# Kernel optimization log

Measured on AMD Instinct MI355X. Metric: run time of the kernel, lower is better.

Reference implementation:

```python
"""One inference step of a 1-layer hybrid streaming encoder (parallel head groups, Hymba style).

Each layer is pre-RMSNorm. A single combined input projection produces, for the mixing width
D_MIX = D_MODEL, the q/k/v of a forgetting-attention head group (FoX, 16 heads), per-head
forget-gate logits, and the q/k/v of a stick-breaking-attention head group (16 heads). Each
group's output is RMS-normalised with its own gain, the groups are concatenated, and one output
projection writes back to the residual. It is followed by a pre-RMSNorm SwiGLU FFN, and a final
RMSNorm is applied at the end.

Inputs:
  x_prompt        (BATCH, SEQ, D_MODEL)        first frames of BATCH new streams (positions 0..SEQ-1)
  x_sample        (DEC_BATCH, DEC_SEQ, D_MODEL) next frames of DEC_BATCH running streams
  cache_fox_k     (DEPTH, DEC_BATCH, PAST_LEN, H_FOX, HEAD_DIM)
  cache_fox_v     (DEPTH, DEC_BATCH, PAST_LEN, H_FOX, HEAD_DIM)
  cache_fox_logf  (DEPTH, DEC_BATCH, PAST_LEN, H_FOX)   log forget value per cached row / head
  cache_sb_k      (DEPTH, DEC_BATCH, PAST_LEN, H_SB, HEAD_DIM)
  cache_sb_v      (DEPTH, DEC_BATCH, PAST_LEN, H_SB, HEAD_DIM)
  weights (stacked over DEPTH, except final_norm)

Returns the tuple
  (y_prompt        (BATCH, SEQ, D_MODEL),
   y_sample        (DEC_BATCH, DEC_SEQ, D_MODEL),
   new_p_fox_k     (DEPTH, BATCH, SEQ, H_FOX, HEAD_DIM),
   new_p_fox_v     (DEPTH, BATCH, SEQ, H_FOX, HEAD_DIM),
   new_p_fox_logf  (DEPTH, BATCH, SEQ, H_FOX),
   new_p_sb_k      (DEPTH, BATCH, SEQ, H_SB, HEAD_DIM),
   new_p_sb_v      (DEPTH, BATCH, SEQ, H_SB, HEAD_DIM),
   new_s_fox_k     (DEPTH, DEC_BATCH, DEC_SEQ, H_FOX, HEAD_DIM),
   new_s_fox_v     (DEPTH, DEC_BATCH, DEC_SEQ, H_FOX, HEAD_DIM),
   new_s_fox_logf  (DEPTH, DEC_BATCH, DEC_SEQ, H_FOX),
   new_s_sb_k      (DEPTH, DEC_BATCH, DEC_SEQ, H_SB, HEAD_DIM),
   new_s_sb_v      (DEPTH, DEC_BATCH, DEC_SEQ, H_SB, HEAD_DIM))
"""
import jax, jax.numpy as jnp
from jax import lax
import numpy as np

D_MODEL = 4096
BATCH = 8
SEQ = 2048
DEPTH = 1
DEC_BATCH = 16
DEC_SEQ = 32
PAST_LEN = 1024

Q_BLOCK = 128
HEAD_DIM = 128
N_HEADS = D_MODEL // HEAD_DIM
H_FOX = N_HEADS // 2
H_SB = N_HEADS - H_FOX
W_FOX = H_FOX * HEAD_DIM
W_SB = H_SB * HEAD_DIM
D_MIX = W_FOX + W_SB
D_IN = 3 * W_FOX + H_FOX + 3 * W_SB
D_FF = ((8 * D_MODEL // 3 + 255) // 256) * 256
EPS = 1e-6
NEG_INF = -1e30
FORGET_BIAS_INIT = 2.0


def _rmsnorm(x, g):
    x32 = x.astype(jnp.float32)
    y = x32 * lax.rsqrt(jnp.mean(x32 * x32, axis=-1, keepdims=True) + EPS)
    return (y * g.astype(jnp.float32)).astype(x.dtype)


def _project(h, w_in, b_forget):
    """Single combined input projection, columns partitioned among both head groups."""
    b, t = h.shape[:2]
    z = h @ w_in
    cuts = np.cumsum([W_FOX, W_FOX, W_FOX, H_FOX, W_SB, W_SB]).tolist()
    qf, kf, vf, fl, qs, ks, vs = jnp.split(z, cuts, axis=-1)
    r_fox = lambda a: a.reshape(b, t, H_FOX, HEAD_DIM)
    r_sb = lambda a: a.reshape(b, t, H_SB, HEAD_DIM)
    logf = jax.nn.log_sigmoid(fl.astype(jnp.float32) + b_forget.astype(jnp.float32))
    return r_fox(qf), r_fox(kf), r_fox(vf), logf, r_sb(qs), r_sb(ks), r_sb(vs)


def _fox_attend(q, k, v, cq, ck, qpos, kpos):
    """Forgetting attention. q (B,Tq,H,D); k,v (B,Tk,H,D); cq (B,Tq,H), ck (B,Tk,H) cumulative log-forget;
    logit[t,s] = q.k/sqrt(d) + (c_t - c_s) = q.k/sqrt(d) + sum_{s<j<=t} log f_j, causal s <= t."""
    s = jnp.einsum('bqhd,bkhd->bhqk', q, k).astype(jnp.float32) * (HEAD_DIM ** -0.5)
    cq32 = jnp.transpose(cq.astype(jnp.float32), (0, 2, 1))
    ck32 = jnp.transpose(ck.astype(jnp.float32), (0, 2, 1))
    s = s + (cq32[..., :, None] - ck32[..., None, :])
    mask = kpos[None, :] <= qpos[:, None]
    s = jnp.where(mask, s, NEG_INF)
    p = jax.nn.softmax(s, axis=-1)
    return jnp.einsum('bhqk,bkhd->bqhd', p.astype(v.dtype), v)


def _sb_attend(q, k, v, qpos, kpos):
    """Stick-breaking attention, strictly causal (s < t):
    A[t,s] = sigmoid(z_ts) * prod_{s<j<t} (1 - sigmoid(z_tj)), computed in log space."""
    z = jnp.einsum('bqhd,bkhd->bhqk', q, k).astype(jnp.float32) * (HEAD_DIM ** -0.5)
    mask = kpos[None, :] < qpos[:, None]
    log_1mb = jnp.where(mask, jax.nn.log_sigmoid(-z), 0.0)
    between = lax.cumsum(log_1mb, axis=3, reverse=True) - log_1mb
    a = jnp.where(mask, jnp.exp(jax.nn.log_sigmoid(z) + between), 0.0)
    return jnp.einsum('bhqk,bkhd->bqhd', a.astype(v.dtype), v)


def _to_blocks(a):
    """(B,T,...) -> (T//Q_BLOCK, B, Q_BLOCK, ...)"""
    b, t = a.shape[:2]
    a = a.reshape((b, t // Q_BLOCK, Q_BLOCK) + a.shape[2:])
    return jnp.moveaxis(a, 1, 0)


def _from_blocks(a):
    """(NB, B, Q_BLOCK, ...) -> (B, NB*Q_BLOCK, ...)"""
    a = jnp.moveaxis(a, 0, 1)
    return a.reshape((a.shape[0], a.shape[1] * a.shape[2]) + a.shape[3:])


def _merge_groups(o_fox, o_sb, g_fox, g_sb, w_out):
    """Per-group RMSNorm, concat over head groups, one output projection."""
    b, t = o_fox.shape[:2]
    a = _rmsnorm(o_fox.reshape(b, t, W_FOX), g_fox)
    s = _rmsnorm(o_sb.reshape(b, t, W_SB), g_sb)
    return jnp.concatenate([a, s], axis=-1) @ w_out


def _swiglu(h, w_gate, w_up, w_down):
    return (jax.nn.silu(h @ w_gate) * (h @ w_up)) @ w_down


def setup_inputs(seed: int = 0) -> dict:
    key = jax.random.key(seed)
    ks = jax.random.split(key, 20)
    f32 = jnp.float32
    nrm = lambda k, shape, scale: jax.random.normal(k, shape, f32) * scale
    cache_kv_fox = (DEPTH, DEC_BATCH, PAST_LEN, H_FOX, HEAD_DIM)
    cache_kv_sb = (DEPTH, DEC_BATCH, PAST_LEN, H_SB, HEAD_DIM)
    return {
        "x_prompt": nrm(ks[0], (BATCH, SEQ, D_MODEL), 1.0),
        "x_sample": nrm(ks[1], (DEC_BATCH, DEC_SEQ, D_MODEL), 1.0),
        "cache_fox_k": nrm(ks[2], cache_kv_fox, 1.0),
        "cache_fox_v": nrm(ks[3], cache_kv_fox, 1.0),
        "cache_fox_logf": jax.nn.log_sigmoid(FORGET_BIAS_INIT + nrm(ks[4], (DEPTH, DEC_BATCH, PAST_LEN, H_FOX), 1.0)),
        "cache_sb_k": nrm(ks[5], cache_kv_sb, 1.0),
        "cache_sb_v": nrm(ks[6], cache_kv_sb, 1.0),
        "attn_norm": 1.0 + nrm(ks[7], (DEPTH, D_MODEL), 0.01),
        "w_in": nrm(ks[8], (DEPTH, D_MODEL, D_IN), D_MODEL ** -0.5),
        "b_forget": FORGET_BIAS_INIT + nrm(ks[9], (DEPTH, H_FOX), 0.1),
        "out_norm_fox": 1.0 + nrm(ks[10], (DEPTH, W_FOX), 0.01),
        "out_norm_sb": 1.0 + nrm(ks[11], (DEPTH, W_SB), 0.01),
        "w_out": nrm(ks[12], (DEPTH, D_MIX, D_MODEL), D_MIX ** -0.5),
        "ffn_norm": 1.0 + nrm(ks[13], (DEPTH, D_MODEL), 0.01),
        "w_gate": nrm(ks[14], (DEPTH, D_MODEL, D_FF), D_MODEL ** -0.5),
        "w_up": nrm(ks[15], (DEPTH, D_MODEL, D_FF), D_MODEL ** -0.5),
        "w_down": nrm(ks[16], (DEPTH, D_FF, D_MODEL), D_FF ** -0.5),
        "final_norm": 1.0 + nrm(ks[17], (D_MODEL,), 0.01),
    }


def reference(x_prompt, x_sample, cache_fox_k, cache_fox_v, cache_fox_logf, cache_sb_k, cache_sb_v,
              attn_norm, w_in, b_forget, out_norm_fox, out_norm_sb, w_out,
              ffn_norm, w_gate, w_up, w_down, final_norm):
    xp, xs = x_prompt, x_sample
    t_p = xp.shape[1]
    t_s = xs.shape[1]
    past = cache_fox_k.shape[2]
    pos_p = jnp.arange(t_p, dtype=jnp.int32)
    pos_all = jnp.arange(past + t_s, dtype=jnp.int32)
    pos_q_s = past + jnp.arange(t_s, dtype=jnp.int32)

    p_fk, p_fv, p_fl, p_sk, p_sv = [], [], [], [], []
    s_fk, s_fv, s_fl, s_sk, s_sv = [], [], [], [], []
    for l in range(DEPTH):
        hp = _rmsnorm(xp, attn_norm[l])
        qf, kf, vf, lf, qsb, ksb, vsb = _project(hp, w_in[l], b_forget[l])
        cf = jnp.cumsum(lf, axis=1)
        o_fox = _from_blocks(lax.map(
            lambda blk: _fox_attend(blk[0], kf, vf, blk[1], cf, blk[2], pos_p),
            (_to_blocks(qf), _to_blocks(cf), pos_p.reshape(-1, Q_BLOCK))))
        o_sb = _from_blocks(lax.map(
            lambda blk: _sb_attend(blk[0], ksb, vsb, blk[1], pos_p),
            (_to_blocks(qsb), pos_p.reshape(-1, Q_BLOCK))))
        xp = xp + _merge_groups(o_fox, o_sb, out_norm_fox[l], out_norm_sb[l], w_out[l])
        xp = xp + _swiglu(_rmsnorm(xp, ffn_norm[l]), w_gate[l], w_up[l], w_down[l])
        p_fk.append(kf); p_fv.append(vf); p_fl.append(lf); p_sk.append(ksb); p_sv.append(vsb)

        hs = _rmsnorm(xs, attn_norm[l])
        qf2, kf2, vf2, lf2, qsb2, ksb2, vsb2 = _project(hs, w_in[l], b_forget[l])
        kf_all = jnp.concatenate([cache_fox_k[l], kf2], axis=1)
        vf_all = jnp.concatenate([cache_fox_v[l], vf2], axis=1)
        cf_all = jnp.cumsum(jnp.concatenate([cache_fox_logf[l].astype(jnp.float32), lf2], axis=1), axis=1)
        ksb_all = jnp.concatenate([cache_sb_k[l], ksb2], axis=1)
        vsb_all = jnp.concatenate([cache_sb_v[l], vsb2], axis=1)
        o_fox2 = _fox_attend(qf2, kf_all, vf_all, cf_all[:, past:], cf_all, pos_q_s, pos_all)
        o_sb2 = _sb_attend(qsb2, ksb_all, vsb_all, pos_q_s, pos_all)
        xs = xs + _merge_groups(o_fox2, o_sb2, out_norm_fox[l], out_norm_sb[l], w_out[l])
        xs = xs + _swiglu(_rmsnorm(xs, ffn_norm[l]), w_gate[l], w_up[l], w_down[l])
        s_fk.append(kf2); s_fv.append(vf2); s_fl.append(lf2); s_sk.append(ksb2); s_sv.append(vsb2)

    y_prompt = _rmsnorm(xp, final_norm)
    y_sample = _rmsnorm(xs, final_norm)
    return (y_prompt, y_sample,
            jnp.stack(p_fk), jnp.stack(p_fv), jnp.stack(p_fl), jnp.stack(p_sk), jnp.stack(p_sv),
            jnp.stack(s_fk), jnp.stack(s_fv), jnp.stack(s_fl), jnp.stack(s_sk), jnp.stack(s_sv))
```

## Files before the change

kernel.hip:

```cpp
#include <hip/hip_runtime.h>
#include <cstdio>
#include <cstdint>

#ifndef MK_N_LAUNCHES
#define MK_N_LAUNCHES 1
#endif

#define GAS __attribute__((address_space(1)))
#define LAS __attribute__((address_space(3)))
typedef unsigned short bf16;
typedef unsigned v4u __attribute__((ext_vector_type(4)));
typedef unsigned v2u __attribute__((ext_vector_type(2)));
typedef float f32x4 __attribute__((ext_vector_type(4)));
typedef float f32x16 __attribute__((ext_vector_type(16)));
typedef short bf16x8 __attribute__((ext_vector_type(8)));
typedef short s16x4 __attribute__((ext_vector_type(4)));
typedef GAS unsigned gu32;

constexpr int DM = 4096, NB = 8, SEQ = 2048, DB = 16, DS = 32, PAST = 1024, HD = 128, NHG = 16;
constexpr int WG = NHG * HD;
constexpr int DFF = 11008;
constexpr int MP = NB * SEQ, MS = DB * DS, MT = MP + MS;
constexpr int DIN = 3 * WG + NHG + 3 * WG;
constexpr int NIN = 6 * WG + 256;
constexpr int TKS = PAST + DS;
constexpr int KVROWS = MP + DB * TKS;
constexpr float EPS = 1e-6f;
constexpr float LOG2E = 1.4426950408889634f;
constexpr float QSCALE = 0.08838834764831845f * LOG2E;

constexpr size_t O_YP = 0, O_YS = O_YP + (size_t)MP * DM;
constexpr size_t O_PFK = O_YS + (size_t)MS * DM, O_PFV = O_PFK + (size_t)MP * WG, O_PFL = O_PFV + (size_t)MP * WG;
constexpr size_t O_PSK = O_PFL + (size_t)MP * NHG, O_PSV = O_PSK + (size_t)MP * WG;
constexpr size_t O_SFK = O_PSV + (size_t)MP * WG, O_SFV = O_SFK + (size_t)MS * WG, O_SFL = O_SFV + (size_t)MS * WG;
constexpr size_t O_SSK = O_SFL + (size_t)MS * NHG, O_SSV = O_SSK + (size_t)MS * WG, O_END = O_SSV + (size_t)MS * WG;

constexpr size_t MiB = 1u << 20;
constexpr size_t WS_CTL = 0, CTL_ZERO_BYTES = 1 * MiB;
constexpr size_t WS_WIN = 2 * MiB;
constexpr size_t WS_WOUT = 100 * MiB;
constexpr size_t WS_WGU = 132 * MiB;
constexpr size_t WS_WDN = 304 * MiB;
constexpr size_t WS_XN = 390 * MiB;
constexpr size_t WS_QO = 522 * MiB;
constexpr size_t WS_KV = 654 * MiB, KV_STRIDE = 130 * MiB;
constexpr size_t WS_ACT = 654 * MiB;
constexpr size_t WS_END = 1174 * MiB;
static_assert((size_t)NIN * DM * 2 == 98 * MiB && (size_t)2 * DFF * DM * 2 == 172 * MiB && (size_t)DM * DFF * 2 == 86 * MiB && (size_t)MT * DM * 2 == 132 * MiB && (size_t)KVROWS * WG * 2 == KV_STRIDE, "ws map");
static_assert(WS_ACT + (size_t)MT * DFF * 2 <= WS_END && WS_KV + 4 * KV_STRIDE == WS_END, "ws map");
constexpr int CW_TMO = 0, CW_CODE = 1, CW_BAR = 4096, CW_SSQ = 16384;
static_assert((CW_SSQ + MT) * 4 <= (int)CTL_ZERO_BYTES, "ctl");

constexpr int NWAVES = 8;
constexpr int RING_OFF = 0, RING_BYTES = 131072;
constexpr int LDSCTL_OFF = RING_BYTES, MISC_OFF = LDSCTL_OFF + 320;
constexpr int LDS_BYTES = 147456;

#define RLX_AGENT __ATOMIC_RELAXED, __HIP_MEMORY_SCOPE_AGENT
#define LDS_WAIT() asm volatile("s_waitcnt lgkmcnt(0)" ::: "memory")
#define VM_WAIT() asm volatile("s_waitcnt vmcnt(0)" ::: "memory")

__device__ __forceinline__ unsigned cvt_pk_bf16(float lo, float hi) { unsigned r; asm volatile("v_cvt_pk_bf16_f32 %0, %1, %2" : "=v"(r) : "v"(lo), "v"(hi)); return r; }

namespace pg8 {
#define PG8_LAS __attribute__((address_space(3)))
typedef unsigned short bf16_t;
constexpr int BM = 256, BK = 64, HALF = 128, HTB = HALF * BK * 2, STAGE_BYTES = 8 * HTB, NXCD = 8, WGM = 8;
__host__ __device__ __forceinline__ int lds_byte(int r, int c) { const int st = (r >> 4) * 2 + (c >> 5), rr = r & 15, cc = c & 31, ob = rr * 64 + cc * 2; return st * 1024 + (ob ^ (((ob >> 9) & 1) << 5)); }
__host__ __device__ __forceinline__ void stage_rc(int b, int& R, int& C) { const int st = b / 1024, sb = b % 1024, swz = sb ^ (((sb >> 9) & 1) << 5); R = (st >> 1) * 16 + swz / 64; C = (st & 1) * 32 + (swz % 64) / 2; }
__host__ __device__ __forceinline__ int perm32(int rho) { const int n = rho >> 4, i = rho & 15; return 8 * (i >> 2) + 4 * n + (i & 3); }
struct Unit { int pm, pn; };
struct Gemm { const bf16_t* A; const bf16_t* Bt; int M, N, K; };
struct StaticOrder {
    int nM, nN, nwg, G, c;
    __host__ __device__ void init(int M, int N, int G_, int c_) { nM = M / BM; nN = N / BM; nwg = nM * nN; G = G_; c = c_; }
    __host__ __device__ bool next(int i, Unit& u) const {
        const long L = (long)i * G + c; if (L >= nwg) return false;
        int wgid = (int)L; { const int q = nwg / NXCD, r = nwg % NXCD, xcd = wgid % NXCD, off = wgid / NXCD; wgid = (xcd < r ? xcd * (q + 1) : r * (q + 1) + (xcd - r) * q) + off; }
        const int nig = WGM * nN, gid = wgid / nig, fm = gid * WGM, gsz = (nM - fm) < WGM ? (nM - fm) : WGM;
        u.pm = fm + ((wgid % nig) % gsz); u.pn = (wgid % nig) / gsz; return true;
    }
    __device__ __forceinline__ void a_ready(const Unit&) const {}
    __device__ __forceinline__ void done(const Unit&) const {}
};
template <class Epi, class Sched, bool ALIGN_EPI = false, bool SP2 = false>
__device__ __forceinline__ void gemm_phase(PG8_LAS unsigned char* lds, const Gemm g, const Sched& S, const Epi& E) {
    const int tid = threadIdx.x, wid = __builtin_amdgcn_readfirstlane(tid >> 6), lane = tid & 63, wr = wid >> 2, wc = wid & 3, fr = lane & 15, fq = lane >> 4;
    const int K = g.K, nt = K / BK;
    unsigned voffA[2], voffB[2];
#pragma unroll
    for (int i = 0; i < 2; ++i) { int R, C; stage_rc(tid * 16 + i * 8192, R, C); const int Rb = Epi::PERM ? ((R & ~31) + perm32(R & 31)) : R;
        voffA[i] = (unsigned)(R * K + C) * 2u; voffB[i] = (unsigned)(Rb * K + C) * 2u; }
    const size_t kstep = (size_t)(BK * 2);
    const size_t hstep = (size_t)HALF * K * 2;
    const size_t tstep = 2 * hstep;
    const unsigned ldsw = (unsigned)wid * 1024u;
    const int aoff = lds_byte(wr * 64 + fr, fq * 8), boff = lds_byte(wc * 32 + fr, fq * 8);
#define PG8_SA(b, h) (((b) * 2 + (h)) * HTB)
#define PG8_SB(b, h) ((4 + (b) * 2 + (h)) * HTB)
#define PG8_STAGE(bufoff, gbase, voff) do { _Pragma("unroll") for (int _i = 0; _i < 2; ++_i) \
        __builtin_amdgcn_global_load_lds((const unsigned*)((const char*)(gbase) + (voff)[_i]), (PG8_LAS unsigned*)(lds + (bufoff) + ldsw + _i * 8192), 16, 0, 0); } while (0)
#define PG8_LDA(dst, b, h) do { _Pragma("unroll") for (int m = 0; m < 4; ++m) _Pragma("unroll") for (int k = 0; k < 2; ++k) dst[m][k] = *(const PG8_LAS bf16x8*)(lds + PG8_SA(b, h) + aoff + m * 2048 + k * 1024); } while (0)
#define PG8_LDB(dst, b, h) do { _Pragma("unroll") for (int n = 0; n < 2; ++n) _Pragma("unroll") for (int k = 0; k < 2; ++k) dst[n][k] = *(const PG8_LAS bf16x8*)(lds + PG8_SB(b, h) + boff + n * 2048 + k * 1024); } while (0)
#define PG8_MMA(ai, bj, At, Bt) do { __builtin_amdgcn_s_setprio(1); _Pragma("unroll") for (int m = 0; m < 4; ++m) _Pragma("unroll") for (int n = 0; n < 2; ++n) _Pragma("unroll") for (int k = 0; k < 2; ++k) \
        acc[ai][bj][m][n] = __builtin_amdgcn_mfma_f32_16x16x32_bf16(Bt[n][k], At[m][k], acc[ai][bj][m][n], 0, 0, 0); __builtin_amdgcn_s_setprio(0); } while (0)
#define PG8_WAIT_V(n) asm volatile("s_waitcnt vmcnt(" #n ")" ::: "memory")
#define PG8_WAIT_L(n) asm volatile("s_waitcnt lgkmcnt(" #n ")" ::: "memory")
#define PG8_BAR __builtin_amdgcn_s_barrier()
#define PG8_SCHED __builtin_amdgcn_sched_barrier(0)
    Unit cur, nxt; int ui = 0;
    if (!S.next(0, cur)) return;
    f32x4 acc[2][2][4][2];
#pragma unroll
    for (int a = 0; a < 2; ++a)
#pragma unroll
        for (int b = 0; b < 2; ++b)
#pragma unroll
            for (int m = 0; m < 4; ++m)
#pragma unroll
                for (int n = 0; n < 2; ++n) acc[a][b][m][n] = (f32x4){0.f, 0.f, 0.f, 0.f};
    bf16x8 At[4][2], B0[2][2], B1[2][2];
    const char* cA = (const char*)g.A + (size_t)cur.pm * tstep; const char* cB = (const char*)g.Bt + (size_t)cur.pn * tstep;
    S.a_ready(cur);
    if constexpr (SP2) {
        PG8_STAGE(PG8_SB(0, 0), cB, voffB); PG8_STAGE(PG8_SB(0, 1), cB + hstep, voffB); PG8_STAGE(PG8_SA(0, 0), cA, voffA); PG8_STAGE(PG8_SA(0, 1), cA + hstep, voffA);
        if (wr == 1) PG8_BAR;
        PG8_WAIT_V(2); PG8_BAR;
        PG8_STAGE(PG8_SB(1, 0), cB + kstep, voffB); PG8_STAGE(PG8_SA(1, 0), cA + kstep, voffA); PG8_STAGE(PG8_SB(1, 1), cB + hstep + kstep, voffB);
        PG8_WAIT_V(6); PG8_BAR;
    } else {
        PG8_STAGE(PG8_SB(0, 0), cB, voffB); PG8_STAGE(PG8_SA(0, 0), cA, voffA); PG8_STAGE(PG8_SB(0, 1), cB + hstep, voffB); PG8_STAGE(PG8_SA(0, 1), cA + hstep, voffA);
        if (wr == 1) PG8_BAR;
        PG8_WAIT_V(4); PG8_BAR;
        PG8_STAGE(PG8_SB(1, 0), cB + kstep, voffB); PG8_STAGE(PG8_SA(1, 0), cA + kstep, voffA); PG8_STAGE(PG8_SB(1, 1), cB + hstep + kstep, voffB);
        PG8_WAIT_V(6); PG8_BAR;
    }
    for (;;) {
        const bool has_next = S.next(ui + 1, nxt);
        const char* nA = has_next ? (const char*)g.A + (size_t)nxt.pm * tstep : cA; const char* nB = has_next ? (const char*)g.Bt + (size_t)nxt.pn * tstep : cB;
        for (int t = 0; t < nt; t += 2) {
            const bool last = (t == nt - 2);
            const char* a1 = cA + (size_t)(t + 1) * kstep;
            const char* a2 = last ? nA : cA + (size_t)(t + 2) * kstep; const char* b2 = last ? nB : cB + (size_t)(t + 2) * kstep;
            const char* a3 = a2 + kstep; const char* b3 = b2 + kstep;
            if (last && has_next) S.a_ready(nxt);
            if constexpr (SP2) {
            PG8_LDB(B0, 0, 0); PG8_LDB(B1, 0, 1); PG8_SCHED; PG8_LDA(At, 0, 0); PG8_STAGE(PG8_SA(1, 1), a1 + hstep, voffA);
            PG8_WAIT_V(8); PG8_WAIT_L(0); PG8_BAR; PG8_MMA(0, 0, At, B0); PG8_MMA(0, 1, At, B1); PG8_BAR; PG8_SCHED;
            PG8_LDA(At, 0, 1); PG8_STAGE(PG8_SB(0, 0), b2, voffB); PG8_STAGE(PG8_SB(0, 1), b2 + hstep, voffB); PG8_STAGE(PG8_SA(0, 0), a2, voffA);
            PG8_WAIT_V(8); PG8_WAIT_L(0); PG8_BAR; PG8_MMA(1, 0, At, B0); PG8_MMA(1, 1, At, B1); PG8_BAR; PG8_SCHED;
            PG8_LDB(B0, 1, 0); PG8_LDB(B1, 1, 1); PG8_SCHED; PG8_LDA(At, 1, 0); PG8_STAGE(PG8_SA(0, 1), a2 + hstep, voffA);
            PG8_WAIT_V(8); PG8_WAIT_L(0); PG8_BAR; PG8_MMA(0, 0, At, B0); PG8_MMA(0, 1, At, B1); PG8_BAR; PG8_SCHED;
            PG8_LDA(At, 1, 1); PG8_STAGE(PG8_SB(1, 0), b3, voffB); PG8_STAGE(PG8_SB(1, 1), b3 + hstep, voffB); PG8_STAGE(PG8_SA(1, 0), a3, voffA);
            PG8_WAIT_V(8); PG8_WAIT_L(0); PG8_BAR; PG8_MMA(1, 0, At, B0); PG8_MMA(1, 1, At, B1); PG8_BAR; PG8_SCHED;
            } else {
            PG8_LDB(B0, 0, 0); PG8_SCHED; PG8_LDA(At, 0, 0); PG8_STAGE(PG8_SA(1, 1), a1 + hstep, voffA);
            PG8_WAIT_L(8); PG8_BAR; PG8_WAIT_L(0); PG8_MMA(0, 0, At, B0); PG8_BAR; PG8_SCHED;
            PG8_LDB(B1, 0, 1); PG8_STAGE(PG8_SB(0, 0), b2, voffB);
            PG8_BAR; PG8_WAIT_L(0); PG8_MMA(0, 1, At, B1); PG8_BAR;
            PG8_LDA(At, 0, 1); PG8_STAGE(PG8_SA(0, 0), a2, voffA);
            PG8_BAR; PG8_WAIT_L(0); PG8_MMA(1, 0, At, B0); PG8_BAR; PG8_SCHED;
            PG8_STAGE(PG8_SB(0, 1), b2 + hstep, voffB);
            PG8_WAIT_V(6); PG8_BAR; PG8_MMA(1, 1, At, B1); PG8_BAR;
            PG8_LDB(B0, 1, 0); PG8_SCHED; PG8_LDA(At, 1, 0); PG8_STAGE(PG8_SA(0, 1), a2 + hstep, voffA);
            PG8_WAIT_L(8); PG8_BAR; PG8_WAIT_L(0); PG8_MMA(0, 0, At, B0); PG8_BAR; PG8_SCHED;
            PG8_LDB(B1, 1, 1); PG8_STAGE(PG8_SB(1, 0), b3, voffB);
            PG8_BAR; PG8_WAIT_L(0); PG8_MMA(0, 1, At, B1); PG8_BAR;
            PG8_LDA(At, 1, 1); PG8_STAGE(PG8_SA(1, 0), a3, voffA);
            PG8_BAR; PG8_WAIT_L(0); PG8_MMA(1, 0, At, B0); PG8_BAR; PG8_SCHED;
            PG8_STAGE(PG8_SB(1, 1), b3 + hstep, voffB);
            PG8_WAIT_V(6); PG8_BAR; PG8_MMA(1, 1, At, B1); PG8_BAR;
            }
        }
        if constexpr (ALIGN_EPI) { if (wr == 0) PG8_BAR; }
        E(acc, cur, wr, wc, fr, fq); S.done(cur);
        if (!has_next) break;
#pragma unroll
        for (int a = 0; a < 2; ++a)
#pragma unroll
            for (int b = 0; b < 2; ++b)
#pragma unroll
                for (int m = 0; m < 4; ++m)
#pragma unroll
                    for (int n = 0; n < 2; ++n) acc[a][b][m][n] = (f32x4){0.f, 0.f, 0.f, 0.f};
        cur = nxt; cA = nA; cB = nB; ++ui;
        if constexpr (ALIGN_EPI) { if (wr == 1) PG8_BAR; }
    }
    PG8_WAIT_V(0);
    if constexpr (!ALIGN_EPI) { if (wr == 0) PG8_BAR; }
    PG8_BAR;
#undef PG8_SA
#undef PG8_SB
#undef PG8_STAGE
#undef PG8_LDA
#undef PG8_LDB
#undef PG8_MMA
#undef PG8_WAIT_V
#undef PG8_WAIT_L
#undef PG8_BAR
#undef PG8_SCHED
}

__device__ __forceinline__ float log_sigmoid_f(float x) { return -(fmaxf(-x, 0.f) + log1pf(expf(-fabsf(x)))); }
struct EpiIn {
    static constexpr bool PERM = true;
    bf16_t* QO; bf16_t* KV; float* out; const float* bfg;
    __device__ __forceinline__ void operator()(const f32x4 (&acc)[2][2][4][2], const Unit& u, int wr, int wc, int fr, int fq) const {
        const int seg = u.pn >> 3;
        const int row0 = u.pm * BM + wr * 64 + fr;
        const int cseg = (u.pn & 7) * BM + wc * 32 + 8 * fq;
        const bool prompt = u.pm < (MP / BM);
        if (seg == 6) {
            if (wc == 0 && fq < 2) {
                const f32x4 b0 = *(const f32x4*)(bfg + 8 * fq), b1 = *(const f32x4*)(bfg + 8 * fq + 4);
#pragma unroll
                for (int ai = 0; ai < 2; ++ai)
#pragma unroll
                    for (int m = 0; m < 4; ++m) { const int row = row0 + ai * HALF + m * 16;
                        float* dst = prompt ? out + O_PFL + (size_t)row * NHG + 8 * fq : out + O_SFL + (size_t)(row - MP) * NHG + 8 * fq;
                        const f32x4 v0 = acc[ai][0][m][0] + b0, v1 = acc[ai][0][m][1] + b1; f32x4 r0, r1;
#pragma unroll
                        for (int j = 0; j < 4; ++j) { r0[j] = log_sigmoid_f(v0[j]); r1[j] = log_sigmoid_f(v1[j]); }
                        *(f32x4*)dst = r0; *(f32x4*)(dst + 4) = r1; }
            }
        } else if (seg == 0 || seg == 3) {
            bf16_t* base = QO + (seg == 3 ? WG : 0) + cseg;
#pragma unroll
            for (int ai = 0; ai < 2; ++ai)
#pragma unroll
                for (int m = 0; m < 4; ++m) { bf16_t* rowp = base + (size_t)(row0 + ai * HALF + m * 16) * DM;
#pragma unroll
                    for (int bj = 0; bj < 2; ++bj) { const f32x4 v0 = acc[ai][bj][m][0] * QSCALE, v1 = acc[ai][bj][m][1] * QSCALE;
                        v4u w; w.x = cvt_pk_bf16(v0[0], v0[1]); w.y = cvt_pk_bf16(v0[2], v0[3]); w.z = cvt_pk_bf16(v1[0], v1[1]); w.w = cvt_pk_bf16(v1[2], v1[3]);
                        *(v4u*)(rowp + bj * HALF) = w; } }
        } else {
            const int kvi = (seg == 1) ? 0 : (seg == 2) ? 1 : (seg == 4) ? 2 : 3;
            bf16_t* kvb = KV + (size_t)kvi * (KV_STRIDE / 2) + cseg;
            float* ob = out + (prompt ? O_PFK + (size_t)kvi * ((size_t)MP * WG) + (kvi >= 2 ? (size_t)MP * NHG : 0)
                                      : O_SFK + (size_t)kvi * ((size_t)MS * WG) + (kvi >= 2 ? (size_t)MS * NHG : 0)) + cseg;
#pragma unroll
            for (int ai = 0; ai < 2; ++ai)
#pragma unroll
                for (int m = 0; m < 4; ++m) { const int row = row0 + ai * HALF + m * 16; const int rs = row - MP;
                    const int kvrow = prompt ? row : MP + (rs >> 5) * TKS + PAST + (rs & 31);
                    const int orow = prompt ? row : rs;
                    bf16_t* rowp = kvb + (size_t)kvrow * WG; float* op = ob + (size_t)orow * WG;
#pragma unroll
                    for (int bj = 0; bj < 2; ++bj) { const f32x4 v0 = acc[ai][bj][m][0], v1 = acc[ai][bj][m][1];
                        v4u w; w.x = cvt_pk_bf16(v0[0], v0[1]); w.y = cvt_pk_bf16(v0[2], v0[3]); w.z = cvt_pk_bf16(v1[0], v1[1]); w.w = cvt_pk_bf16(v1[2], v1[3]);
                        *(v4u*)(rowp + bj * HALF) = w; if (!prompt) { *(f32x4*)(op + bj * HALF) = v0; *(f32x4*)(op + bj * HALF + 4) = v1; } } }
        }
    }
};
struct EpiX2 {
    static constexpr bool PERM = true;
    const float* rp; const float* rs; bf16_t* X2; float* ssq;
    __device__ __forceinline__ void operator()(const f32x4 (&acc)[2][2][4][2], const Unit& u, int wr, int wc, int fr, int fq) const {
        const int row0 = u.pm * BM + wr * 64 + fr, col0 = u.pn * BM + wc * 32 + 8 * fq;
        const bool prompt = u.pm < (MP / BM);
#pragma unroll
        for (int ai = 0; ai < 2; ++ai)
#pragma unroll
            for (int m = 0; m < 4; ++m) { const int row = row0 + ai * HALF + m * 16;
                const float* rr = (prompt ? rp + (size_t)row * DM : rs + (size_t)(row - MP) * DM) + col0; bf16_t* op = X2 + (size_t)row * DM + col0;
                f32x4 rv[2][2];
#pragma unroll
                for (int bj = 0; bj < 2; ++bj)
#pragma unroll
                    for (int n = 0; n < 2; ++n) rv[bj][n] = *(const f32x4*)(rr + bj * HALF + n * 4);
                float s = 0.f;
#pragma unroll
                for (int bj = 0; bj < 2; ++bj) { const f32x4 v0 = acc[ai][bj][m][0] + rv[bj][0], v1 = acc[ai][bj][m][1] + rv[bj][1];
                    s += (v0[0] * v0[0] + v0[1] * v0[1]) + (v0[2] * v0[2] + v0[3] * v0[3]) + (v1[0] * v1[0] + v1[1] * v1[1]) + (v1[2] * v1[2] + v1[3] * v1[3]);
                    v4u w; w.x = cvt_pk_bf16(v0[0], v0[1]); w.y = cvt_pk_bf16(v0[2], v0[3]); w.z = cvt_pk_bf16(v1[0], v1[1]); w.w = cvt_pk_bf16(v1[2], v1[3]);
                    *(v4u*)(op + bj * HALF) = w; }
                s += __shfl_xor(s, 16); s += __shfl_xor(s, 32);
                if (fq == 0) __hip_atomic_fetch_add(ssq + row, s, __ATOMIC_RELAXED, __HIP_MEMORY_SCOPE_AGENT); }
    }
};
struct EpiDown {
    static constexpr bool PERM = true;
    const bf16_t* X2; float* out;
    __device__ __forceinline__ void operator()(const f32x4 (&acc)[2][2][4][2], const Unit& u, int wr, int wc, int fr, int fq) const {
        const int row0 = u.pm * BM + wr * 64 + fr, col0 = u.pn * BM + wc * 32 + 8 * fq;
#pragma unroll
        for (int ai = 0; ai < 2; ++ai)
#pragma unroll
            for (int m = 0; m < 4; ++m) { const size_t off = (size_t)(row0 + ai * HALF + m * 16) * DM + col0;
                v4u xv[2];
#pragma unroll
                for (int bj = 0; bj < 2; ++bj) xv[bj] = *(const v4u*)(X2 + off + bj * HALF);
#pragma unroll
                for (int bj = 0; bj < 2; ++bj) { const v4u x = xv[bj];
                    const f32x4 r0 = {__uint_as_float(x.x << 16), __uint_as_float(x.x & 0xffff0000u), __uint_as_float(x.y << 16), __uint_as_float(x.y & 0xffff0000u)};
                    const f32x4 r1 = {__uint_as_float(x.z << 16), __uint_as_float(x.z & 0xffff0000u), __uint_as_float(x.w << 16), __uint_as_float(x.w & 0xffff0000u)};
                    *(f32x4*)(out + off + bj * HALF) = acc[ai][bj][m][0] + r0; *(f32x4*)(out + off + bj * HALF + 4) = acc[ai][bj][m][1] + r1; } }
    }
};
struct EpiGlu {
    static constexpr bool PERM = true;
    bf16_t* ACT; const float* ssq;
    __device__ __forceinline__ void operator()(const f32x4 (&acc)[2][2][4][2], const Unit& u, int wr, int wc, int fr, int fq) const {
        const int row0 = u.pm * BM + wr * 64 + fr, col0 = u.pn * HALF + wc * 32 + 8 * fq;
#pragma unroll
        for (int ai = 0; ai < 2; ++ai)
#pragma unroll
            for (int m = 0; m < 4; ++m) { const int row = row0 + ai * HALF + m * 16; bf16_t* rowp = ACT + (size_t)row * DFF + col0; float r[8];
                const float rstd = rsqrtf(ssq[row] * (1.f / DM) + EPS);
#pragma unroll
                for (int n = 0; n < 2; ++n)
#pragma unroll
                    for (int j = 0; j < 4; ++j) { const float g = acc[ai][0][m][n][j] * rstd, up = acc[ai][1][m][n][j] * rstd;
                        r[n * 4 + j] = g * __builtin_amdgcn_rcpf(1.0f + __builtin_amdgcn_exp2f(-g * LOG2E)) * up; }
                v4u w; w.x = cvt_pk_bf16(r[0], r[1]); w.y = cvt_pk_bf16(r[2], r[3]); w.z = cvt_pk_bf16(r[4], r[5]); w.w = cvt_pk_bf16(r[6], r[7]);
                *(v4u*)rowp = w; }
    }
};
}

namespace att {
constexpr int SHM_V = 16384, SHM_K = 16384;
constexpr int OFF_V = 0, OFF_K = 2 * SHM_V, OFF_WS = 4 * 16384, OFF_U = OFF_WS + NWAVES * 256, OFF_SCAN = OFF_U + (2048 + 64) * 4, ATT_LDS = OFF_SCAN + 64;
static_assert(ATT_LDS <= RING_BYTES, "attention LDS");
#define KSWZ(row, colB) ((row) * 256 + ((colB) ^ (((row) & 7) << 4)))
#define SBAR() __builtin_amdgcn_sched_barrier(0)
__device__ __forceinline__ int slot32(int k) { return (k & 3) | (((k >> 2) & 3) << 3) | (((k >> 4) & 1) << 2); }
__device__ __forceinline__ int v_st(int k, int c) { const int kk = (k & ~0xC) | ((k & 4) << 1) | ((k & 8) >> 1); return ((kk >> 3) * 4 + (c >> 5)) * 512 + ((kk & 7) * 32 + (c & 31)) * 2; }
__device__ __forceinline__ int v_rd_base(int lane) { return ((lane & 3) << 3) | (((lane >> 2) & 3) << 6) | (((lane >> 4) & 1) << 5) | (((lane >> 5) & 1) << 8); }
constexpr int v_rd_off(int d0, int ks, int half) { return d0 * 512 + ks * 4096 + half * 2048; }
__device__ __forceinline__ int crow(int r, int hi) { return (r & 3) + 8 * (r >> 2) + 4 * hi; }
__device__ __forceinline__ float partner(float x, int hi) { auto rr = __builtin_amdgcn_permlane32_swap(__float_as_uint(x), __float_as_uint(x), false, false); return __uint_as_float(hi ? rr[0] : rr[1]); }

__device__ __forceinline__ void qkt(f32x16& p0, f32x16& p1, LAS const unsigned char* Kt, int r32, int hi, const bf16x8* qr) {
    p0 = f32x16{}; p1 = f32x16{};
    LAS const unsigned char* kb[4];
#pragma unroll
    for (int dd = 0; dd < 4; ++dd) kb[dd] = Kt + KSWZ(r32, (dd * 16 + hi * 8) * 2);
#pragma unroll
    for (int d0 = 0; d0 < 8; ++d0) { LAS const unsigned char* a = kb[d0 & 3] + (d0 >> 2) * 128;
        const bf16x8 b0 = *(LAS const bf16x8*)a;
        const bf16x8 b1 = *(LAS const bf16x8*)(a + 32 * 256);
        p0 = __builtin_amdgcn_mfma_f32_32x32x16_bf16(b0, qr[d0], p0, 0, 0, 0);
        p1 = __builtin_amdgcn_mfma_f32_32x32x16_bf16(b1, qr[d0], p1, 0, 0, 0); }
}
__device__ __forceinline__ void pv_tile(f32x16* o, int vb0, bf16x8 pa0, bf16x8 pa1, bf16x8 pa2, bf16x8 pa3) {
#define TRRD(dst, off) asm volatile("ds_read_b64_tr_b16 %0, %1 offset:%2" : "=&v"(dst) : "v"(vb0), "i"(off) : "memory")
#define PV_D0(d0) do { s16x4 l0, l1, l2, l3, h0, h1, h2, h3; constexpr int b_ = v_rd_off(d0, 0, 0); \
        TRRD(l0, b_); TRRD(h0, b_ + 2048); TRRD(l1, b_ + 4096); TRRD(h1, b_ + 6144); TRRD(l2, b_ + 8192); TRRD(h2, b_ + 10240); TRRD(l3, b_ + 12288); TRRD(h3, b_ + 14336); \
        asm volatile("s_waitcnt lgkmcnt(0)" ::: "memory"); SBAR(); \
        o[d0] = __builtin_amdgcn_mfma_f32_32x32x16_bf16(pa0, (bf16x8){l0[0], l0[1], l0[2], l0[3], h0[0], h0[1], h0[2], h0[3]}, o[d0], 0, 0, 0); \
        o[d0] = __builtin_amdgcn_mfma_f32_32x32x16_bf16(pa1, (bf16x8){l1[0], l1[1], l1[2], l1[3], h1[0], h1[1], h1[2], h1[3]}, o[d0], 0, 0, 0); \
        o[d0] = __builtin_amdgcn_mfma_f32_32x32x16_bf16(pa2, (bf16x8){l2[0], l2[1], l2[2], l2[3], h2[0], h2[1], h2[2], h2[3]}, o[d0], 0, 0, 0); \
        o[d0] = __builtin_amdgcn_mfma_f32_32x32x16_bf16(pa3, (bf16x8){l3[0], l3[1], l3[2], l3[3], h3[0], h3[1], h3[2], h3[3]}, o[d0], 0, 0, 0); } while (0)
    PV_D0(0); PV_D0(1); PV_D0(2); PV_D0(3);
#undef PV_D0
#undef TRRD
}
#define PK4(P, B_, OUT) do { unsigned a0 = cvt_pk_bf16(P[B_+0], P[B_+1]), a1 = cvt_pk_bf16(P[B_+2], P[B_+3]); \
        unsigned b0 = cvt_pk_bf16(P[B_+4], P[B_+5]), b1 = cvt_pk_bf16(P[B_+6], P[B_+7]); \
        auto r0 = __builtin_amdgcn_permlane32_swap(a0, b0, false, false); auto r1 = __builtin_amdgcn_permlane32_swap(a1, b1, false, false); \
        v4u w = {r0[0], r1[0], r0[1], r1[1]}; OUT = __builtin_bit_cast(bf16x8, w); } while (0)

template <class F> __device__ __forceinline__ void scan_u(LAS float* U, LAS float* scan, int n, F lf) {
    const int tid = threadIdx.x, lane = tid & 63, wid = tid >> 6, t0 = 4 * tid;
    float v0 = t0 < n ? lf(t0) : 0.f, v1 = t0 + 1 < n ? lf(t0 + 1) : 0.f, v2 = t0 + 2 < n ? lf(t0 + 2) : 0.f, v3 = t0 + 3 < n ? lf(t0 + 3) : 0.f;
    v1 += v0; v2 += v1; v3 += v2;
    float x = v3;
#pragma unroll
    for (int o = 1; o < 64; o <<= 1) { const float y = __shfl_up(x, o); if (lane >= o) x += y; }
    if (lane == 63) scan[wid] = x;
    __syncthreads();
    float pre = x - v3;
    for (int w = 0; w < wid; ++w) pre += scan[w];
    f32x4 r = {-(v0 + pre) * LOG2E, -(v1 + pre) * LOG2E, -(v2 + pre) * LOG2E, -(v3 + pre) * LOG2E};
    *(LAS f32x4*)(U + t0) = r;
    __syncthreads();
}

__device__ __forceinline__ int islot(int rho) { return (rho & 0x23) | (((rho >> 3) & 3) << 2) | (((rho >> 2) & 1) << 4); }
template <int MODE>
__device__ __forceinline__ void attn_unit(LAS unsigned char* lds, const bf16* Q, const bf16* K, const bf16* V, bf16* O, int P0, int Tk, int nact) {
    const int tid = threadIdx.x, wid = __builtin_amdgcn_readfirstlane(tid >> 6), lane = tid & 63, r32 = lane & 31, hi = lane >> 5;
    const bool active = wid < nact;
    const int nrows = 32 * nact;
    const int NT = (P0 + nrows + 63) >> 6;
    LAS unsigned char* V_lds = lds + OFF_V; LAS unsigned char* K_lds = lds + OFF_K;
    LAS float* wsf = (LAS float*)(lds + OFF_WS) + wid * 64; LAS float* li_l = wsf; LAS float* al_l = wsf + 32;
    LAS const float* U = (LAS const float*)(lds + OFF_U);
    int kkey[2], kcol[2], vkey[2], vcol[2];
#pragma unroll
    for (int i = 0; i < 2; ++i) {
        const int q = wid * 2 + i;
        { const int rho = q * 4 + (lane >> 4), cpos = lane & 15; kkey[i] = islot(rho); kcol[i] = (cpos ^ (rho & 7)) * 8; }
        { const int sub = q * 2 + (lane >> 5), kk = (sub >> 2) * 8 + ((lane & 31) >> 2), ks = (kk & ~0xC) | ((kk & 4) << 1) | ((kk & 8) >> 1); vkey[i] = islot(ks); vcol[i] = (sub & 3) * 32 + (lane & 3) * 8; }
    }
    const int vb0 = (int)(size_t)V_lds + v_rd_base(lane);
    const int qlo = P0 + wid * 32, tq = qlo + r32;
    bf16x8 qr[8];
    if (active) {
#pragma unroll
        for (int d0 = 0; d0 < 8; ++d0) qr[d0] = *(const bf16x8*)(Q + (size_t)(wid * 32 + r32) * DM + d0 * 16 + hi * 8);
    } else {
#pragma unroll
        for (int d0 = 0; d0 < 8; ++d0) qr[d0] = bf16x8{};
    }
#define TILE_OF(t) (MODE == 0 ? (t) : NT - 1 - (t))
#define STAGE(j, bf) do { _Pragma("unroll") for (int _i = 0; _i < 2; ++_i) { \
        int kk_ = (j) * 64 + kkey[_i]; kk_ = kk_ < Tk ? kk_ : Tk - 1; int vk_ = (j) * 64 + vkey[_i]; vk_ = vk_ < Tk ? vk_ : Tk - 1; \
        __builtin_amdgcn_global_load_lds((const unsigned*)(K + (size_t)kk_ * WG + kcol[_i]), (LAS unsigned*)(K_lds + (bf) * SHM_K + (wid * 2 + _i) * 1024), 16, 0, 0); \
        __builtin_amdgcn_global_load_lds((const unsigned*)(V + (size_t)vk_ * WG + vcol[_i]), (LAS unsigned*)(V_lds + (bf) * SHM_V + (wid * 2 + _i) * 1024), 16, 0, 0); } } while (0)
    STAGE(TILE_OF(0), 0); VM_WAIT();
    __syncthreads();
    float m_reg = -1e30f, l_reg = 0.f, carry = 0.f;
    f32x16 o[4] = {};
    for (int t = 0; t < NT; ++t) {
        const int j = TILE_OF(t), kb = j * 64, bufo = (t & 1) * SHM_K;
        if (t + 1 < NT) STAGE(TILE_OF(t + 1), (t + 1) & 1);
        if (active && kb <= qlo + 31) {
            f32x16 p0, p1;
            qkt(p0, p1, K_lds + bufo, r32, hi, qr);
            bf16x8 pa0, pa1, pa2, pa3;
            const int dq = tq - kb - 16 * hi;
            const bool need_mask = kb + 63 >= qlo;
            if (MODE == 0) {
                LAS const f32x4* up0 = (LAS const f32x4*)(U + kb + 16 * hi); LAS const f32x4* up1 = (LAS const f32x4*)(U + kb + 32 + 16 * hi);
#pragma unroll
                for (int g = 0; g < 4; ++g) { const f32x4 a = up0[g], b = up1[g];
#pragma unroll
                    for (int jj = 0; jj < 4; ++jj) { p0[4 * g + jj] += a[jj]; p1[4 * g + jj] += b[jj]; } }
                if (need_mask) { const float NEG = -__builtin_inff();
#pragma unroll
                    for (int r = 0; r < 16; ++r) { if (r > dq) p0[r] = NEG; if (r + 32 > dq) p1[r] = NEG; } }
                float pmax = p0[0];
#pragma unroll
                for (int r = 1; r < 16; ++r) pmax = fmaxf(pmax, p0[r]);
#pragma unroll
                for (int r = 0; r < 16; ++r) pmax = fmaxf(pmax, p1[r]);
                pmax = fmaxf(pmax, partner(pmax, hi));
                const float mn = fmaxf(m_reg, pmax);
                const float alpha = __builtin_amdgcn_exp2f(m_reg - mn);
                m_reg = mn;
                float ps = 0.f;
#pragma unroll
                for (int r = 0; r < 16; ++r) { p0[r] = __builtin_amdgcn_exp2f(p0[r] - mn); p1[r] = __builtin_amdgcn_exp2f(p1[r] - mn); ps += p0[r] + p1[r]; }
                ps += partner(ps, hi);
                l_reg = l_reg * alpha + ps;
                if (hi == 0) al_l[r32] = alpha;
                LDS_WAIT();
#pragma unroll
                for (int g = 0; g < 4; ++g) { const f32x4 a = *(LAS const f32x4*)(al_l + 8 * g + 4 * hi);
#pragma unroll
                    for (int jj = 0; jj < 4; ++jj)
#pragma unroll
                        for (int d_ = 0; d_ < 4; ++d_) o[d_][4 * g + jj] *= a[jj]; }
            } else {
                f32x16 l1;
#pragma unroll
                for (int r = 0; r < 16; ++r) l1[r] = -(fmaxf(p1[r], 0.f) + __builtin_amdgcn_logf(1.0f + __builtin_amdgcn_exp2f(-fabsf(p1[r]))));
                if (need_mask) {
#pragma unroll
                    for (int r = 0; r < 16; ++r) if (r + 32 >= dq) l1[r] = 0.f; }
#pragma unroll
                for (int r = 14; r >= 0; --r) l1[r] += l1[r + 1];
                const float T1 = l1[0], oT1 = partner(T1, hi);
                const float off1 = carry + (hi ? 0.f : oT1);
#pragma unroll
                for (int r = 0; r < 16; ++r) p1[r] = __builtin_amdgcn_exp2f(p1[r] + l1[r] + off1);
                if (need_mask) {
#pragma unroll
                    for (int r = 0; r < 16; ++r) if (r + 32 >= dq) p1[r] = 0.f; }
                f32x16 l0;
#pragma unroll
                for (int r = 0; r < 16; ++r) l0[r] = -(fmaxf(p0[r], 0.f) + __builtin_amdgcn_logf(1.0f + __builtin_amdgcn_exp2f(-fabsf(p0[r]))));
                if (need_mask) {
#pragma unroll
                    for (int r = 0; r < 16; ++r) if (r >= dq) l0[r] = 0.f; }
#pragma unroll
                for (int r = 14; r >= 0; --r) l0[r] += l0[r + 1];
                const float T0 = l0[0], oT0 = partner(T0, hi);
                const float off0 = carry + T1 + oT1 + (hi ? 0.f : oT0);
                carry += (T0 + oT0) + (T1 + oT1);
#pragma unroll
                for (int r = 0; r < 16; ++r) p0[r] = __builtin_amdgcn_exp2f(p0[r] + l0[r] + off0);
                if (need_mask) {
#pragma unroll
                    for (int r = 0; r < 16; ++r) if (r >= dq) p0[r] = 0.f; }
            }
            PK4(p0, 0, pa0); PK4(p0, 8, pa1); PK4(p1, 0, pa2); PK4(p1, 8, pa3);
            pv_tile(o, vb0 + bufo, pa0, pa1, pa2, pa3);
        }
        VM_WAIT();
        __syncthreads();
    }
    if (active) {
        if (MODE == 0) {
            if (hi == 0) li_l[r32] = 1.0f / l_reg;
            LDS_WAIT();
#pragma unroll
            for (int g = 0; g < 4; ++g) { const f32x4 a = *(LAS const f32x4*)(li_l + 8 * g + 4 * hi);
#pragma unroll
                for (int jj = 0; jj < 4; ++jj)
#pragma unroll
                    for (int d_ = 0; d_ < 4; ++d_) o[d_][4 * g + jj] *= a[jj]; }
        }
        bf16* Ow = O + (size_t)(wid * 32) * DM;
#pragma unroll
        for (int r = 0; r < 16; ++r) { const int orow = crow(r, hi);
#pragma unroll
            for (int d0 = 0; d0 < 4; ++d0) { const float v = o[d0][r]; const float vn = __shfl_xor(v, 1);
                if ((r32 & 1) == 0) *(unsigned*)(Ow + (size_t)orow * DM + d0 * 32 + r32) = cvt_pk_bf16(v, vn); } }
    }
    __syncthreads();
#undef TILE_OF
#undef STAGE
}
#undef PK4
}

#define XB_TMO      128
#define XB_XCNT(j)  (256  + 64 * (j))
#define XB_XSUB(j)  (1280 + 64 * (j))
#define XB_XGEN(j)  (2304 + 64 * (j))
#define XB_TOP      3328
#define XB_TOPGEN   3392
#define XCD_BAR_WORDS 3456
#define XB_SPIN_CAP (1u << 18)
__device__ __forceinline__ unsigned xb_ld(unsigned* p)              { return __hip_atomic_load(p, __ATOMIC_RELAXED, __HIP_MEMORY_SCOPE_AGENT); }
__device__ __forceinline__ unsigned xb_add(unsigned* p, unsigned v) { return __hip_atomic_fetch_add(p, v, __ATOMIC_RELAXED, __HIP_MEMORY_SCOPE_AGENT); }
__device__ __forceinline__ unsigned xb_xcc_id() { return (unsigned)__builtin_amdgcn_s_getreg((3 << 11) | 20) & 0xFu; }
#define XB_SPIN(cond, bar) do { unsigned _sp = 0; while (cond) { __builtin_amdgcn_s_sleep(1); \
    if ((++_sp & 255u) == 0u) { if (xb_ld(&(bar)[XB_TMO])) break; if (_sp > XB_SPIN_CAP) { atomicAdd(&(bar)[XB_TMO], 1u); break; } } } } while (0)
struct XcdBarrier { unsigned* bar; unsigned x; volatile LAS unsigned* st; };
__device__ __forceinline__ XcdBarrier xcd_barrier_post(unsigned* bar, volatile LAS unsigned* st) {
    XcdBarrier b; b.bar = bar; b.x = xb_xcc_id(); b.st = st;
    if (threadIdx.x == 0) (void)xb_add(&bar[XB_XCNT(b.x)], 1u);
    return b;
}
__device__ __forceinline__ void xcd_barrier_complete(unsigned* bar, unsigned x, unsigned& nloc, unsigned& nx) {
    const unsigned G = gridDim.x * gridDim.y * gridDim.z;
    unsigned sum, cnt, mine, sp = 0u;
    for (;;) {
        sum = 0u; cnt = 0u; mine = 0u;
#pragma unroll
        for (unsigned j = 0; j < 16; ++j) { const unsigned c = xb_ld(&bar[XB_XCNT(j)]); sum += c; cnt += (c > 0u) ? 1u : 0u; mine = (j == x) ? c : mine; }
        if (sum == G) break;
        __builtin_amdgcn_s_sleep(1);
        if ((++sp & 255u) == 0u) { if (xb_ld(&bar[XB_TMO])) break; if (sp > XB_SPIN_CAP) { atomicAdd(&bar[XB_TMO], 1u); break; } }
    }
    nloc = mine > 0u ? mine : 1u; nx = cnt > 0u ? cnt : 1u;
}
__device__ __forceinline__ void xcd_barrier(const XcdBarrier& b) {
    asm volatile("s_waitcnt vmcnt(0)" ::: "memory");
    __syncthreads();
    if (threadIdx.x == 0) {
        unsigned* bar = b.bar;
        __builtin_amdgcn_s_waitcnt(0);
        unsigned nloc = b.st[0], nx = b.st[1];
        if (nloc == 0u) { xcd_barrier_complete(bar, b.x, nloc, nx); b.st[0] = nloc; b.st[1] = nx; }
        const unsigned old = xb_add(&bar[XB_XSUB(b.x)], 1u);
        const unsigned gen = old / nloc;
        if (old + 1u == (gen + 1u) * nloc) {
            __builtin_amdgcn_fence(__ATOMIC_RELEASE, "agent");
            asm volatile("s_waitcnt vmcnt(0)" ::: "memory");
            const unsigned og = xb_add(&bar[XB_TOP], 1u);
            const unsigned tg = og / nx;
            if (og + 1u == (tg + 1u) * nx) xb_add(&bar[XB_TOPGEN], 1u);
            else XB_SPIN(xb_ld(&bar[XB_TOPGEN]) == tg, bar);
            __builtin_amdgcn_fence(__ATOMIC_ACQUIRE, "agent");
            xb_add(&bar[XB_XGEN(b.x)], 1u);
            asm volatile("s_waitcnt vmcnt(0)" ::: "memory");
        } else {
            XB_SPIN(xb_ld(&bar[XB_XGEN(b.x)]) == gen, bar);
            __builtin_amdgcn_fence(__ATOMIC_ACQUIRE, "agent");
            asm volatile("s_waitcnt vmcnt(0)" ::: "memory");
        }
    }
    __syncthreads();
}

struct Args { const float* in[18]; float* out; unsigned char* ws; int ph_lo, ph_hi; };

__device__ __forceinline__ float wave_sum(float v) {
#pragma unroll
    for (int o = 1; o < 64; o <<= 1) v += __shfl_xor(v, o);
    return v;
}
__device__ __forceinline__ void tr_item(const float* W, int ldw, int K, int k0, int nsrc0, int ncols, bf16* WT, int drow0, LAS float* scr, int lane, const float* ksc = nullptr) {
    const int c = lane & 31;
#pragma unroll 8
    for (int i = 0; i < 32; ++i) { const int kk = 2 * i + (lane >> 5); float w = (c < ncols) ? W[(size_t)(k0 + kk) * ldw + nsrc0 + c] : 0.f; if (ksc) w *= ksc[k0 + kk]; scr[kk * 33 + c] = w; }
    LDS_WAIT(); asm volatile("" ::: "memory");
    const int c8 = lane & 7;
#pragma unroll
    for (int j = 0; j < 4; ++j) { const int n = (lane >> 3) + 8 * j; const LAS float* s = scr + (8 * c8) * 33 + n;
        v4u o; o.x = cvt_pk_bf16(s[0 * 33], s[1 * 33]); o.y = cvt_pk_bf16(s[2 * 33], s[3 * 33]); o.z = cvt_pk_bf16(s[4 * 33], s[5 * 33]); o.w = cvt_pk_bf16(s[6 * 33], s[7 * 33]);
        if (n < ncols) *(GAS v4u*)(WT + (size_t)(drow0 + n) * K + k0 + 8 * c8) = o; }
    LDS_WAIT(); asm volatile("" ::: "memory");
}
__device__ __forceinline__ void rms_row_bf16(const float* xrow, const float* g, bf16* orow, int lane) {
    const f32x4* xr = (const f32x4*)xrow + lane; const f32x4* gr = (const f32x4*)g + lane;
    f32x4 v[16]; float s = 0.f;
#pragma unroll
    for (int j = 0; j < 16; ++j) { v[j] = xr[64 * j]; s += (v[j].x * v[j].x + v[j].y * v[j].y) + (v[j].z * v[j].z + v[j].w * v[j].w); }
    const float rstd = rsqrtf(wave_sum(s) * (1.f / DM) + EPS);
    v2u* o8 = (v2u*)orow + lane;
#pragma unroll
    for (int j = 0; j < 16; ++j) { const f32x4 gg = gr[64 * j]; v2u w; w.x = cvt_pk_bf16(v[j].x * rstd * gg.x, v[j].y * rstd * gg.y); w.y = cvt_pk_bf16(v[j].z * rstd * gg.z, v[j].w * rstd * gg.w); o8[64 * j] = w; }
}
__device__ __forceinline__ float bf_lo(unsigned w) { return __uint_as_float(w << 16); }
__device__ __forceinline__ float bf_hi(unsigned w) { return __uint_as_float(w & 0xffff0000u); }

__global__ void __launch_bounds__(NWAVES * 64, 2) fwd_kernel(Args args) {
    extern __shared__ __attribute__((aligned(16))) unsigned char lds_raw[];
    LAS unsigned char* lds = (LAS unsigned char*)lds_raw;
    volatile LAS unsigned* MISC = (volatile LAS unsigned*)(lds + MISC_OFF);
    const int tid = threadIdx.x, lane = tid & 63, wave = __builtin_amdgcn_readfirstlane(tid >> 6);
    const int G = gridDim.x; const int bx = blockIdx.x; const int vcu = (G % 8 == 0) ? (bx % 8) * (G / 8) + bx / 8 : bx;
    unsigned char* ws = args.ws; float* out = args.out;
    gu32* ctl = (gu32*)(ws + WS_CTL);
    const float* x_prompt = args.in[0]; const float* x_sample = args.in[1];
    const float* cache_fk = args.in[2]; const float* cache_fv = args.in[3]; const float* cache_fl = args.in[4]; const float* cache_sk = args.in[5]; const float* cache_sv = args.in[6];
    const float* g_attn = args.in[7]; const float* w_in = args.in[8]; const float* b_forget = args.in[9]; const float* g_of = args.in[10]; const float* g_os = args.in[11];
    const float* w_out = args.in[12]; const float* g_ffn = args.in[13]; const float* w_gate = args.in[14]; const float* w_up = args.in[15]; const float* w_down = args.in[16]; const float* g_final = args.in[17];
    bf16* Win_t = (bf16*)(ws + WS_WIN); bf16* Wout_t = (bf16*)(ws + WS_WOUT); bf16* Wgu_t = (bf16*)(ws + WS_WGU); bf16* Wdn_t = (bf16*)(ws + WS_WDN);
    bf16* XN = (bf16*)(ws + WS_XN); bf16* QO = (bf16*)(ws + WS_QO); bf16* KVB = (bf16*)(ws + WS_KV); bf16* ACT = (bf16*)(ws + WS_ACT);

    for (int u = tid; u < (LDS_BYTES - LDSCTL_OFF) / 4; u += NWAVES * 64) ((LAS unsigned*)(lds + LDSCTL_OFF))[u] = 0u;
    __syncthreads();
    XcdBarrier bar; bar.bar = (unsigned*)(ctl + CW_BAR); bar.x = 0; bar.st = nullptr;
    if (MK_N_LAUNCHES == 1) bar = xcd_barrier_post((unsigned*)(ctl + CW_BAR), MISC + 8);
    const int lo = args.ph_lo, hi_ph = args.ph_hi;
#ifndef PH_MASK
#define PH_MASK 0x1ff
#endif
#define IN(k) (((PH_MASK >> (k)) & 1) && lo <= (k) && (k) < hi_ph)
#define BOTH(k) (IN(k) && IN((k) + 1))
#define GRID_BAR() do { if (MK_N_LAUNCHES == 1) xcd_barrier(bar); } while (0)
    const int gw = vcu * NWAVES + wave, NGW = G * NWAVES;

    if (IN(0)) {
        LAS float* scr = (LAS float*)(lds + RING_OFF + wave * 16384);
        constexpr int KB4 = DM / 64;
        constexpr int I_INA = KB4 * (3 * WG / 32), I_INB = I_INA, I_FL = KB4, I_OUT = KB4 * (DM / 32), I_G = KB4 * (DFF / 32), I_U = I_G, I_D = (DFF / 64) * (DM / 32);
        constexpr int NITEMS = I_INA + I_INB + I_FL + I_OUT + I_G + I_U + I_D;
        for (int it = gw; it < NITEMS; it += NGW) {
            int r = it;
            if (r < I_INA) { const int kb = r / 192, nb = r % 192; tr_item(w_in, DIN, DM, 64 * kb, 32 * nb, 32, Win_t, 32 * nb, scr, lane); continue; } r -= I_INA;
            if (r < I_INB) { const int kb = r / 192, nb = r % 192; tr_item(w_in, DIN, DM, 64 * kb, 3 * WG + NHG + 32 * nb, 32, Win_t, 3 * WG + 32 * nb, scr, lane); continue; } r -= I_INB;
            if (r < I_FL) { tr_item(w_in, DIN, DM, 64 * r, 3 * WG, 16, Win_t, 6 * WG, scr, lane); continue; } r -= I_FL;
            if (r < I_OUT) { const int kb = r / 128, nb = r % 128; tr_item(w_out, DM, DM, 64 * kb, 32 * nb, 32, Wout_t, 32 * nb, scr, lane); continue; } r -= I_OUT;
            if (r < I_G) { const int kb = r / 344, nb = r % 344; const int n0 = 32 * nb; tr_item(w_gate, DFF, DM, 64 * kb, n0, 32, Wgu_t, (n0 >> 7) * 256 + (n0 & 127), scr, lane, g_ffn); continue; } r -= I_G;
            if (r < I_U) { const int kb = r / 344, nb = r % 344; const int n0 = 32 * nb; tr_item(w_up, DFF, DM, 64 * kb, n0, 32, Wgu_t, (n0 >> 7) * 256 + 128 + (n0 & 127), scr, lane, g_ffn); continue; } r -= I_U;
            { const int kb = r / 128, nb = r % 128; tr_item(w_down, DM, DFF, 64 * kb, 32 * nb, 32, Wdn_t, 32 * nb, scr, lane); }
        }
        for (int i = gw * 64 + lane; i < 240 * DM / 8; i += NGW * 64) *(v4u*)(Win_t + (size_t)(6 * WG + 16) * DM + (size_t)i * 8) = (v4u){0u, 0u, 0u, 0u};
        for (int m = gw; m < MT; m += NGW) rms_row_bf16(m < MP ? x_prompt + (size_t)m * DM : x_sample + (size_t)(m - MP) * DM, g_attn, XN + (size_t)m * DM, lane);
        for (int it = gw; it < 4 * DB * PAST; it += NGW) { const int kvi = it / (DB * PAST), rr = it % (DB * PAST), b = rr / PAST, t = rr % PAST;
            const float* src = (kvi == 0 ? cache_fk : kvi == 1 ? cache_fv : kvi == 2 ? cache_sk : cache_sv) + (size_t)rr * WG;
            bf16* dst = KVB + (size_t)kvi * (KV_STRIDE / 2) + (size_t)(MP + b * TKS + t) * WG;
#pragma unroll
            for (int j = 0; j < 8; ++j) { const f32x4 v = ((const f32x4*)src)[lane + 64 * j]; v2u w; w.x = cvt_pk_bf16(v.x, v.y); w.y = cvt_pk_bf16(v.z, v.w); ((v2u*)dst)[lane + 64 * j] = w; } }
        if (BOTH(0)) GRID_BAR();
    }

    if (IN(1)) {
        pg8::Gemm g{XN, Win_t, MT, NIN, DM}; pg8::StaticOrder S; S.init(MT, NIN, G, bx);
        pg8::EpiIn E{QO, KVB, out, b_forget};
        pg8::gemm_phase<pg8::EpiIn, pg8::StaticOrder, true, true>(lds + RING_OFF, g, S, E);
        if (BOTH(1)) GRID_BAR();
    }

    if (IN(2)) {
        LAS float* U = (LAS float*)(lds + att::OFF_U); LAS float* scn = (LAS float*)(lds + att::OFF_SCAN);
        constexpr int N_ITEMS = 512 + 512 + 256 + 256;
        for (int it = vcu; it < N_ITEMS; it += G) {
            if (it < 1024) {
                const int mode = it >> 9, r = it & 511, bh = r >> 2, pi = r & 3, b = bh >> 4, h = bh & 15;
                const bf16* Kp = KVB + (size_t)(mode * 2) * (KV_STRIDE / 2) + (size_t)(b * SEQ) * WG + h * HD;
                const bf16* Vp = Kp + (KV_STRIDE / 2);
                bf16* Qp = QO + (size_t)(b * SEQ) * DM + mode * WG + h * HD;
                if (mode == 0) {
                    const float* lf = out + O_PFL + (size_t)(b * SEQ) * NHG + h;
                    att::scan_u(U, scn, SEQ, [&](int t) { return lf[(size_t)t * NHG]; });
                }
#pragma unroll 1
                for (int pass = 0; pass < 2; ++pass) { const int qb = pass ? 7 - pi : pi; bf16* Qb = Qp + (size_t)(qb * 256) * DM;
#ifndef NO_FOX
                    if (mode == 0) att::attn_unit<0>(lds + RING_OFF, Qb, Kp, Vp, Qb, qb * 256, SEQ, 8);
#endif
#ifndef NO_SB
                    if (mode == 1) att::attn_unit<1>(lds + RING_OFF, Qb, Kp, Vp, Qb, qb * 256, SEQ, 8);
#endif
 }
            } else {
                const int r = it - 1024, mode = r >> 8, bh = r & 255, b = bh >> 4, h = bh & 15;
                const bf16* Kp = KVB + (size_t)(mode * 2) * (KV_STRIDE / 2) + (size_t)(MP + b * TKS) * WG + h * HD;
                const bf16* Vp = Kp + (KV_STRIDE / 2);
                bf16* Qb = QO + (size_t)(MP + b * DS) * DM + mode * WG + h * HD;
                if (mode == 0) {
                    const float* lfc = cache_fl + (size_t)(b * PAST) * NHG + h; const float* lfn = out + O_SFL + (size_t)(b * DS) * NHG + h;
                    att::scan_u(U, scn, TKS, [&](int t) { return t < PAST ? lfc[(size_t)t * NHG] : lfn[(size_t)(t - PAST) * NHG]; });
#ifndef NO_FOX
                    att::attn_unit<0>(lds + RING_OFF, Qb, Kp, Vp, Qb, PAST, TKS, 1);
#endif
                } else {
#ifndef NO_SB
                    att::attn_unit<1>(lds + RING_OFF, Qb, Kp, Vp, Qb, PAST, TKS, 1);
#endif
                }
            }
        }
        if (BOTH(2)) GRID_BAR();
    }

    if (IN(3)) {
        for (int m = gw; m < MT; m += NGW) { v4u* row = (v4u*)(QO + (size_t)m * DM) + lane;
            v4u v[8]; float sf = 0.f, ss = 0.f;
#pragma unroll
            for (int j = 0; j < 8; ++j) { v[j] = row[64 * j]; float s = 0.f;
#pragma unroll
                for (int e = 0; e < 4; ++e) { const float a = bf_lo(v[j][e]), b = bf_hi(v[j][e]); s += a * a + b * b; }
                if (j < 4) sf += s; else ss += s; }
            const float rf = rsqrtf(wave_sum(sf) * (1.f / WG) + EPS), rs = rsqrtf(wave_sum(ss) * (1.f / WG) + EPS);
#pragma unroll
            for (int j = 0; j < 8; ++j) { const float rr = j < 4 ? rf : rs; const float* gp = (j < 4 ? g_of : g_os) + (lane + 64 * (j & 3)) * 8;
                const f32x4 g0 = *(const f32x4*)gp, g1 = *(const f32x4*)(gp + 4); v4u w;
                w.x = cvt_pk_bf16(bf_lo(v[j].x) * rr * g0.x, bf_hi(v[j].x) * rr * g0.y); w.y = cvt_pk_bf16(bf_lo(v[j].y) * rr * g0.z, bf_hi(v[j].y) * rr * g0.w);
                w.z = cvt_pk_bf16(bf_lo(v[j].z) * rr * g1.x, bf_hi(v[j].z) * rr * g1.y); w.w = cvt_pk_bf16(bf_lo(v[j].w) * rr * g1.z, bf_hi(v[j].w) * rr * g1.w);
                row[64 * j] = w; } }
        { constexpr size_t CH_PER = (size_t)MP * WG / 8, NCH = 4 * CH_PER;
          for (size_t g = (size_t)gw * 64 + lane; g < NCH; g += (size_t)NGW * 64) { const int kvi = (int)(g / CH_PER); const size_t rem = g % CH_PER;
              const v4u x = *(const v4u*)(KVB + (size_t)kvi * (KV_STRIDE / 2) + rem * 8);
              float* dst = out + O_PFK + (size_t)kvi * ((size_t)MP * WG) + (kvi >= 2 ? (size_t)MP * NHG : 0) + rem * 8;
              *(f32x4*)dst = (f32x4){bf_lo(x.x), bf_hi(x.x), bf_lo(x.y), bf_hi(x.y)}; *(f32x4*)(dst + 4) = (f32x4){bf_lo(x.z), bf_hi(x.z), bf_lo(x.w), bf_hi(x.w)}; } }
        if (BOTH(3)) GRID_BAR();
    }

    float* SSQ = (float*)(ctl + CW_SSQ);
    if (IN(4)) {
        pg8::Gemm g{QO, Wout_t, MT, DM, DM}; pg8::StaticOrder S; S.init(MT, DM, G, bx);
        pg8::EpiX2 E{x_prompt, x_sample, XN, SSQ};
        pg8::gemm_phase<pg8::EpiX2, pg8::StaticOrder, true, true>(lds + RING_OFF, g, S, E);
        if (BOTH(4)) GRID_BAR();
    }

    if (IN(6)) {
        pg8::Gemm g{XN, Wgu_t, MT, 2 * DFF, DM}; pg8::StaticOrder S; S.init(MT, 2 * DFF, G, bx);
        pg8::EpiGlu E{ACT, SSQ};
        pg8::gemm_phase<pg8::EpiGlu, pg8::StaticOrder, true, true>(lds + RING_OFF, g, S, E);
        if (BOTH(6)) GRID_BAR();
    }

    if (IN(7)) {
        pg8::Gemm g{ACT, Wdn_t, MT, DM, DFF}; pg8::StaticOrder S; S.init(MT, DM, G, bx);
        pg8::EpiDown E{XN, out};
        pg8::gemm_phase<pg8::EpiDown, pg8::StaticOrder, true, true>(lds + RING_OFF, g, S, E);
        if (BOTH(7)) GRID_BAR();
    }

    if (IN(8)) {
        for (int m = gw; m < MT; m += NGW) { f32x4* xr = (f32x4*)(out + (size_t)m * DM) + lane; const f32x4* gr = (const f32x4*)g_final + lane;
            f32x4 v[16]; float s = 0.f;
#pragma unroll
            for (int j = 0; j < 16; ++j) { v[j] = xr[64 * j]; s += (v[j].x * v[j].x + v[j].y * v[j].y) + (v[j].z * v[j].z + v[j].w * v[j].w); }
            const float rstd = rsqrtf(wave_sum(s) * (1.f / DM) + EPS);
#pragma unroll
            for (int j = 0; j < 16; ++j) { const f32x4 gg = gr[64 * j]; xr[64 * j] = v[j] * rstd * gg; } }
    }
#undef IN
#undef BOTH
#undef GRID_BAR
}

extern "C" void kernel_launch(void* const* d_in, const int* in_sizes, int n_in, void* d_out, int out_size, void* d_ws, size_t ws_size, hipStream_t stream) {
    static int grid = 0;
    if (grid == 0) {
        if (n_in != 18 || (size_t)out_size != O_END || ws_size < WS_END) { fprintf(stderr, "kernel_launch: unexpected shapes (n_in %d, out %d, ws %zu)\n", n_in, out_size, ws_size); grid = -1; return; }
        int dev = 0, cus = 0;
        if (hipGetDevice(&dev) != hipSuccess || hipDeviceGetAttribute(&cus, hipDeviceAttributeMultiprocessorCount, dev) != hipSuccess) { grid = -1; return; }
        if (hipFuncSetAttribute((const void*)fwd_kernel, hipFuncAttributeMaxDynamicSharedMemorySize, LDS_BYTES) != hipSuccess) { fprintf(stderr, "kernel_launch: hipFuncSetAttribute failed\n"); grid = -1; return; }
        int per_cu = 0;
        if (hipOccupancyMaxActiveBlocksPerMultiprocessor(&per_cu, (const void*)fwd_kernel, NWAVES * 64, LDS_BYTES) != hipSuccess || per_cu < 1) fprintf(stderr, "kernel_launch: occupancy query says %d\n", per_cu);
        (void)hipGetLastError();
        grid = cus;
    }
    if (grid < 0) return;
    (void)hipMemsetAsync((char*)d_ws + WS_CTL, 0, CTL_ZERO_BYTES, stream);
    Args a{};
    for (int i = 0; i < 18; ++i) a.in[i] = (const float*)d_in[i];
    a.out = (float*)d_out; a.ws = (unsigned char*)d_ws;
#if MK_N_LAUNCHES == 1
    a.ph_lo = 0; a.ph_hi = 9;
    hipLaunchKernelGGL(fwd_kernel, dim3(grid), dim3(NWAVES * 64), LDS_BYTES, stream, a);
#else
    for (int p = 0; p < 9; ++p) { a.ph_lo = p; a.ph_hi = p + 1; hipLaunchKernelGGL(fwd_kernel, dim3(grid), dim3(NWAVES * 64), LDS_BYTES, stream, a); }
#endif
}
```

Before: 7.442 ms.

## Split-K the sample rows of the down GEMM and pipeline weight transposes

The down-projection GEMM gets a new scheduler that gives the 32 decode-sample tiles an 8-way split-K into fp32 partial buffers, which the final RMSNorm phase reduces. The aim is to balance the tail wave on a 256-block grid. Several other changes ride along. The attention online softmax skips the rescale when no row max grew, and the weight transpose loads are double-buffered with vectorised reads. The KV bf16-to-fp32 copy is unrolled four-wide, and a probe repeat loop is added around the gate/up GEMM. These add 64 MiB of workspace and a G==256 special case, and any other grid size falls back to a different path.

Measured after the change: 7.116 ms. 1.05x faster.

```diff
diff --git a/kernel.hip b/kernel.hip
--- a/kernel.hip
+++ b/kernel.hip
@@ -45,9 +45,10 @@
 constexpr size_t WS_QO = 522 * MiB;
 constexpr size_t WS_KV = 654 * MiB, KV_STRIDE = 130 * MiB;
 constexpr size_t WS_ACT = 654 * MiB;
-constexpr size_t WS_END = 1174 * MiB;
+constexpr size_t WS_PART = 1174 * MiB;
+constexpr size_t WS_END = 1238 * MiB;
 static_assert((size_t)NIN * DM * 2 == 98 * MiB && (size_t)2 * DFF * DM * 2 == 172 * MiB && (size_t)DM * DFF * 2 == 86 * MiB && (size_t)MT * DM * 2 == 132 * MiB && (size_t)KVROWS * WG * 2 == KV_STRIDE, "ws map");
-static_assert(WS_ACT + (size_t)MT * DFF * 2 <= WS_END && WS_KV + 4 * KV_STRIDE == WS_END, "ws map");
+static_assert(WS_ACT + (size_t)MT * DFF * 2 <= WS_PART && WS_KV + 4 * KV_STRIDE == WS_PART && WS_PART + (size_t)8 * MS * DM * 4 == WS_END, "ws map");
 constexpr int CW_TMO = 0, CW_CODE = 1, CW_BAR = 4096, CW_SSQ = 16384;
 static_assert((CW_SSQ + MT) * 4 <= (int)CTL_ZERO_BYTES, "ctl");
 
@@ -69,24 +70,40 @@
 __host__ __device__ __forceinline__ int lds_byte(int r, int c) { const int st = (r >> 4) * 2 + (c >> 5), rr = r & 15, cc = c & 31, ob = rr * 64 + cc * 2; return st * 1024 + (ob ^ (((ob >> 9) & 1) << 5)); }
 __host__ __device__ __forceinline__ void stage_rc(int b, int& R, int& C) { const int st = b / 1024, sb = b % 1024, swz = sb ^ (((sb >> 9) & 1) << 5); R = (st >> 1) * 16 + swz / 64; C = (st & 1) * 32 + (swz % 64) / 2; }
 __host__ __device__ __forceinline__ int perm32(int rho) { const int n = rho >> 4, i = rho & 15; return 8 * (i >> 2) + 4 * n + (i & 3); }
-struct Unit { int pm, pn; };
+struct Unit { int pm, pn, kt0, nkt, ks; };
 struct Gemm { const bf16_t* A; const bf16_t* Bt; int M, N, K; };
 struct StaticOrder {
-    int nM, nN, nwg, G, c;
-    __host__ __device__ void init(int M, int N, int G_, int c_) { nM = M / BM; nN = N / BM; nwg = nM * nN; G = G_; c = c_; }
-    __host__ __device__ bool next(int i, Unit& u) const {
+    int nM, nN, nwg, G, c, nkt_full;
+    __host__ __device__ void init(int M, int N, int K, int G_, int c_) { nM = M / BM; nN = N / BM; nwg = nM * nN; G = G_; c = c_; nkt_full = K / BK; }
+    __host__ __device__ __forceinline__ void decode(int L, int& pm, int& pn) const {
+        int wgid = L; { const int q = nwg / NXCD, r = nwg % NXCD, xcd = wgid % NXCD, off = wgid / NXCD; wgid = (xcd < r ? xcd * (q + 1) : r * (q + 1) + (xcd - r) * q) + off; }
+        const int nig = WGM * nN, gid = wgid / nig, fm = gid * WGM, gsz = (nM - fm) < WGM ? (nM - fm) : WGM;
+        pm = fm + ((wgid % nig) % gsz); pn = (wgid % nig) / gsz;
+    }
+    __host__ __device__ __forceinline__ bool next(int i, Unit& u) const {
         const long L = (long)i * G + c; if (L >= nwg) return false;
-        int wgid = (int)L; { const int q = nwg / NXCD, r = nwg % NXCD, xcd = wgid % NXCD, off = wgid / NXCD; wgid = (xcd < r ? xcd * (q + 1) : r * (q + 1) + (xcd - r) * q) + off; }
-        const int nig = WGM * nN, gid = wgid / nig, fm = gid * WGM, gsz = (nM - fm) < WGM ? (nM - fm) : WGM;
-        u.pm = fm + ((wgid % nig) % gsz); u.pn = (wgid % nig) / gsz; return true;
+        int pm, pn; decode((int)L, pm, pn);
+        u.pm = pm; u.pn = pn; u.kt0 = 0; u.nkt = nkt_full; u.ks = -1; return true;
     }
     __device__ __forceinline__ void a_ready(const Unit&) const {}
     __device__ __forceinline__ void done(const Unit&) const {}
+};
+struct DownOrder : StaticOrder {
+    __device__ __forceinline__ bool next(int i, Unit& u) const {
+        const long L = (long)i * G + c; const bool g256 = (G == 256);
+        if (g256 ? (i > 4) : (L >= nwg + 32)) return false;
+        const bool stat = g256 ? (i < 4) : (L < nwg), spl = g256 && i == 4;
+        const int tile = g256 ? (c >> 3) : (int)(L - nwg), ks = c & 7;
+        int pm, pn; decode(stat ? (int)L : 0, pm, pn);
+        u.pm = stat ? pm : MP / BM + (tile >> 4); u.pn = stat ? pn : (tile & 15);
+        u.ks = spl ? ks : -1; u.kt0 = spl ? (ks < 6 ? 22 * ks : 132 + 20 * (ks - 6)) : 0; u.nkt = spl ? (ks < 6 ? 22 : 20) : nkt_full;
+        return true;
+    }
 };
 template <class Epi, class Sched, bool ALIGN_EPI = false, bool SP2 = false>
 __device__ __forceinline__ void gemm_phase(PG8_LAS unsigned char* lds, const Gemm g, const Sched& S, const Epi& E) {
     const int tid = threadIdx.x, wid = __builtin_amdgcn_readfirstlane(tid >> 6), lane = tid & 63, wr = wid >> 2, wc = wid & 3, fr = lane & 15, fq = lane >> 4;
-    const int K = g.K, nt = K / BK;
+    const int K = g.K;
     unsigned voffA[2], voffB[2];
 #pragma unroll
     for (int i = 0; i < 2; ++i) { int R, C; stage_rc(tid * 16 + i * 8192, R, C); const int Rb = Epi::PERM ? ((R & ~31) + perm32(R & 31)) : R;
@@ -120,7 +137,7 @@
 #pragma unroll
                 for (int n = 0; n < 2; ++n) acc[a][b][m][n] = (f32x4){0.f, 0.f, 0.f, 0.f};
     bf16x8 At[4][2], B0[2][2], B1[2][2];
-    const char* cA = (const char*)g.A + (size_t)cur.pm * tstep; const char* cB = (const char*)g.Bt + (size_t)cur.pn * tstep;
+    const char* cA = (const char*)g.A + (size_t)cur.pm * tstep + (size_t)cur.kt0 * kstep; const char* cB = (const char*)g.Bt + (size_t)cur.pn * tstep + (size_t)cur.kt0 * kstep;
     S.a_ready(cur);
     if constexpr (SP2) {
         PG8_STAGE(PG8_SB(0, 0), cB, voffB); PG8_STAGE(PG8_SB(0, 1), cB + hstep, voffB); PG8_STAGE(PG8_SA(0, 0), cA, voffA); PG8_STAGE(PG8_SA(0, 1), cA + hstep, voffA);
@@ -137,7 +154,8 @@
     }
     for (;;) {
         const bool has_next = S.next(ui + 1, nxt);
-        const char* nA = has_next ? (const char*)g.A + (size_t)nxt.pm * tstep : cA; const char* nB = has_next ? (const char*)g.Bt + (size_t)nxt.pn * tstep : cB;
+        const char* nA = has_next ? (const char*)g.A + (size_t)nxt.pm * tstep + (size_t)nxt.kt0 * kstep : cA; const char* nB = has_next ? (const char*)g.Bt + (size_t)nxt.pn * tstep + (size_t)nxt.kt0 * kstep : cB;
+        const int nt = cur.nkt;
         for (int t = 0; t < nt; t += 2) {
             const bool last = (t == nt - 2);
             const char* a1 = cA + (size_t)(t + 1) * kstep;
@@ -280,9 +298,19 @@
 };
 struct EpiDown {
     static constexpr bool PERM = true;
-    const bf16_t* X2; float* out;
+    const bf16_t* X2; float* out; float* part;
     __device__ __forceinline__ void operator()(const f32x4 (&acc)[2][2][4][2], const Unit& u, int wr, int wc, int fr, int fq) const {
         const int row0 = u.pm * BM + wr * 64 + fr, col0 = u.pn * BM + wc * 32 + 8 * fq;
+        if (u.ks >= 0) {
+            float* pb = part + (size_t)u.ks * ((size_t)MS * DM);
+#pragma unroll
+            for (int ai = 0; ai < 2; ++ai)
+#pragma unroll
+                for (int m = 0; m < 4; ++m) { float* op = pb + (size_t)(row0 + ai * HALF + m * 16 - MP) * DM + col0;
+#pragma unroll
+                    for (int bj = 0; bj < 2; ++bj) { *(f32x4*)(op + bj * HALF) = acc[ai][bj][m][0]; *(f32x4*)(op + bj * HALF + 4) = acc[ai][bj][m][1]; } }
+            return;
+        }
 #pragma unroll
         for (int ai = 0; ai < 2; ++ai)
 #pragma unroll
@@ -404,7 +432,7 @@
 #pragma unroll
         for (int d0 = 0; d0 < 8; ++d0) qr[d0] = bf16x8{};
     }
-#define TILE_OF(t) (MODE == 0 ? (t) : NT - 1 - (t))
+#define TILE_OF(t) (NT - 1 - (t))
 #define STAGE(j, bf) do { _Pragma("unroll") for (int _i = 0; _i < 2; ++_i) { \
         int kk_ = (j) * 64 + kkey[_i]; kk_ = kk_ < Tk ? kk_ : Tk - 1; int vk_ = (j) * 64 + vkey[_i]; vk_ = vk_ < Tk ? vk_ : Tk - 1; \
         __builtin_amdgcn_global_load_lds((const unsigned*)(K + (size_t)kk_ * WG + kcol[_i]), (LAS unsigned*)(K_lds + (bf) * SHM_K + (wid * 2 + _i) * 1024), 16, 0, 0); \
@@ -438,21 +466,24 @@
                 for (int r = 0; r < 16; ++r) pmax = fmaxf(pmax, p1[r]);
                 pmax = fmaxf(pmax, partner(pmax, hi));
                 const float mn = fmaxf(m_reg, pmax);
-                const float alpha = __builtin_amdgcn_exp2f(m_reg - mn);
-                m_reg = mn;
+                const bool grew = __any(mn > m_reg);
                 float ps = 0.f;
 #pragma unroll
                 for (int r = 0; r < 16; ++r) { p0[r] = __builtin_amdgcn_exp2f(p0[r] - mn); p1[r] = __builtin_amdgcn_exp2f(p1[r] - mn); ps += p0[r] + p1[r]; }
                 ps += partner(ps, hi);
-                l_reg = l_reg * alpha + ps;
-                if (hi == 0) al_l[r32] = alpha;
-                LDS_WAIT();
-#pragma unroll
-                for (int g = 0; g < 4; ++g) { const f32x4 a = *(LAS const f32x4*)(al_l + 8 * g + 4 * hi);
-#pragma unroll
-                    for (int jj = 0; jj < 4; ++jj)
-#pragma unroll
-                        for (int d_ = 0; d_ < 4; ++d_) o[d_][4 * g + jj] *= a[jj]; }
+                if (grew) {
+                    const float alpha = __builtin_amdgcn_exp2f(m_reg - mn);
+                    l_reg = l_reg * alpha + ps;
+                    if (hi == 0) al_l[r32] = alpha;
+                    LDS_WAIT();
+#pragma unroll
+                    for (int g = 0; g < 4; ++g) { const f32x4 a = *(LAS const f32x4*)(al_l + 8 * g + 4 * hi);
+#pragma unroll
+                        for (int jj = 0; jj < 4; ++jj)
+#pragma unroll
+                            for (int d_ = 0; d_ < 4; ++d_) o[d_][4 * g + jj] *= a[jj]; }
+                } else l_reg += ps;
+                m_reg = mn;
             } else {
                 f32x16 l1;
 #pragma unroll
@@ -585,10 +616,16 @@
     for (int o = 1; o < 64; o <<= 1) v += __shfl_xor(v, o);
     return v;
 }
-__device__ __forceinline__ void tr_item(const float* W, int ldw, int K, int k0, int nsrc0, int ncols, bf16* WT, int drow0, LAS float* scr, int lane, const float* ksc = nullptr) {
-    const int c = lane & 31;
-#pragma unroll 8
-    for (int i = 0; i < 32; ++i) { const int kk = 2 * i + (lane >> 5); float w = (c < ncols) ? W[(size_t)(k0 + kk) * ldw + nsrc0 + c] : 0.f; if (ksc) w *= ksc[k0 + kk]; scr[kk * 33 + c] = w; }
+__device__ __forceinline__ void tr_load(f32x4 (&r)[8], const float* W, int ldw, int k0, int n0, int lane) {
+    const float* p = W + (size_t)(k0 + (lane >> 3)) * ldw + n0 + 4 * (lane & 7);
+#pragma unroll
+    for (int j = 0; j < 8; ++j) r[j] = *(const f32x4*)(p + (size_t)(8 * j) * ldw);
+}
+__device__ __forceinline__ void tr_proc(const f32x4 (&r)[8], const float* ksc, int K, int k0, int ncols, bf16* WT, int drow0, LAS float* scr, int lane) {
+    const int c = 4 * (lane & 7);
+#pragma unroll
+    for (int j = 0; j < 8; ++j) { const int kk = 8 * j + (lane >> 3); const float sc = ksc ? ksc[k0 + kk] : 1.f; LAS float* d = scr + kk * 33 + c;
+        d[0] = r[j].x * sc; d[1] = r[j].y * sc; d[2] = r[j].z * sc; d[3] = r[j].w * sc; }
     LDS_WAIT(); asm volatile("" ::: "memory");
     const int c8 = lane & 7;
 #pragma unroll
@@ -623,7 +660,7 @@
     const float* g_attn = args.in[7]; const float* w_in = args.in[8]; const float* b_forget = args.in[9]; const float* g_of = args.in[10]; const float* g_os = args.in[11];
     const float* w_out = args.in[12]; const float* g_ffn = args.in[13]; const float* w_gate = args.in[14]; const float* w_up = args.in[15]; const float* w_down = args.in[16]; const float* g_final = args.in[17];
     bf16* Win_t = (bf16*)(ws + WS_WIN); bf16* Wout_t = (bf16*)(ws + WS_WOUT); bf16* Wgu_t = (bf16*)(ws + WS_WGU); bf16* Wdn_t = (bf16*)(ws + WS_WDN);
-    bf16* XN = (bf16*)(ws + WS_XN); bf16* QO = (bf16*)(ws + WS_QO); bf16* KVB = (bf16*)(ws + WS_KV); bf16* ACT = (bf16*)(ws + WS_ACT);
+    bf16* XN = (bf16*)(ws + WS_XN); bf16* QO = (bf16*)(ws + WS_QO); bf16* KVB = (bf16*)(ws + WS_KV); bf16* ACT = (bf16*)(ws + WS_ACT); float* PART = (float*)(ws + WS_PART);
 
     for (int u = tid; u < (LDS_BYTES - LDSCTL_OFF) / 4; u += NWAVES * 64) ((LAS unsigned*)(lds + LDSCTL_OFF))[u] = 0u;
     __syncthreads();
@@ -643,16 +680,32 @@
         constexpr int KB4 = DM / 64;
         constexpr int I_INA = KB4 * (3 * WG / 32), I_INB = I_INA, I_FL = KB4, I_OUT = KB4 * (DM / 32), I_G = KB4 * (DFF / 32), I_U = I_G, I_D = (DFF / 64) * (DM / 32);
         constexpr int NITEMS = I_INA + I_INB + I_FL + I_OUT + I_G + I_U + I_D;
-        for (int it = gw; it < NITEMS; it += NGW) {
-            int r = it;
-            if (r < I_INA) { const int kb = r / 192, nb = r % 192; tr_item(w_in, DIN, DM, 64 * kb, 32 * nb, 32, Win_t, 32 * nb, scr, lane); continue; } r -= I_INA;
-            if (r < I_INB) { const int kb = r / 192, nb = r % 192; tr_item(w_in, DIN, DM, 64 * kb, 3 * WG + NHG + 32 * nb, 32, Win_t, 3 * WG + 32 * nb, scr, lane); continue; } r -= I_INB;
-            if (r < I_FL) { tr_item(w_in, DIN, DM, 64 * r, 3 * WG, 16, Win_t, 6 * WG, scr, lane); continue; } r -= I_FL;
-            if (r < I_OUT) { const int kb = r / 128, nb = r % 128; tr_item(w_out, DM, DM, 64 * kb, 32 * nb, 32, Wout_t, 32 * nb, scr, lane); continue; } r -= I_OUT;
-            if (r < I_G) { const int kb = r / 344, nb = r % 344; const int n0 = 32 * nb; tr_item(w_gate, DFF, DM, 64 * kb, n0, 32, Wgu_t, (n0 >> 7) * 256 + (n0 & 127), scr, lane, g_ffn); continue; } r -= I_G;
-            if (r < I_U) { const int kb = r / 344, nb = r % 344; const int n0 = 32 * nb; tr_item(w_up, DFF, DM, 64 * kb, n0, 32, Wgu_t, (n0 >> 7) * 256 + 128 + (n0 & 127), scr, lane, g_ffn); continue; } r -= I_U;
-            { const int kb = r / 128, nb = r % 128; tr_item(w_down, DM, DFF, 64 * kb, 32 * nb, 32, Wdn_t, 32 * nb, scr, lane); }
+#define TR_DECODE(it_, W_, ksc_, WT_, ldw_, K_, k0_, n0_, nc_, dr_) do { int r_ = (it_); ksc_ = nullptr; nc_ = 32; ldw_ = DIN; K_ = DM; W_ = w_in; WT_ = Win_t; \
+            if (r_ < I_INA) { const int kb = r_ / 192, nb = r_ % 192; k0_ = 64 * kb; n0_ = 32 * nb; dr_ = 32 * nb; } \
+            else if ((r_ -= I_INA) < I_INB) { const int kb = r_ / 192, nb = r_ % 192; k0_ = 64 * kb; n0_ = 3 * WG + NHG + 32 * nb; dr_ = 3 * WG + 32 * nb; } \
+            else if ((r_ -= I_INB) < I_FL) { k0_ = 64 * r_; n0_ = 3 * WG; nc_ = 16; dr_ = 6 * WG; } \
+            else if ((r_ -= I_FL) < I_OUT) { const int kb = r_ / 128, nb = r_ % 128; W_ = w_out; ldw_ = DM; WT_ = Wout_t; k0_ = 64 * kb; n0_ = 32 * nb; dr_ = 32 * nb; } \
+            else if ((r_ -= I_OUT) < I_G) { const int kb = r_ / 344, nb = r_ % 344; W_ = w_gate; ldw_ = DFF; WT_ = Wgu_t; ksc_ = g_ffn; k0_ = 64 * kb; n0_ = 32 * nb; dr_ = (n0_ >> 7) * 256 + (n0_ & 127); } \
+            else if ((r_ -= I_G) < I_U) { const int kb = r_ / 344, nb = r_ % 344; W_ = w_up; ldw_ = DFF; WT_ = Wgu_t; ksc_ = g_ffn; k0_ = 64 * kb; n0_ = 32 * nb; dr_ = (n0_ >> 7) * 256 + 128 + (n0_ & 127); } \
+            else { r_ -= I_U; const int kb = r_ / 128, nb = r_ % 128; W_ = w_down; ldw_ = DM; K_ = DFF; WT_ = Wdn_t; k0_ = 64 * kb; n0_ = 32 * nb; dr_ = 32 * nb; } } while (0)
+        if (gw < NITEMS) {
+            const float* W; const float* ksc; bf16* WT; int ldw, K, k0, n0, nc, dr;
+            f32x4 ra[8], rb[8];
+            int it = gw;
+            TR_DECODE(it, W, ksc, WT, ldw, K, k0, n0, nc, dr);
+            tr_load(ra, W, ldw, k0, n0, lane);
+            for (;;) {
+                const int itn = it + NGW; const bool more = itn < NITEMS;
+                const float* W2 = W; const float* ksc2 = ksc; bf16* WT2 = WT; int ldw2 = ldw, K2 = K, k02 = k0, n02 = n0, nc2 = nc, dr2 = dr;
+                if (more) { TR_DECODE(itn, W2, ksc2, WT2, ldw2, K2, k02, n02, nc2, dr2); tr_load(rb, W2, ldw2, k02, n02, lane); }
+                tr_proc(ra, ksc, K, k0, nc, WT, dr, scr, lane);
+                if (!more) break;
+#pragma unroll
+                for (int j = 0; j < 8; ++j) ra[j] = rb[j];
+                W = W2; ksc = ksc2; WT = WT2; ldw = ldw2; K = K2; k0 = k02; n0 = n02; nc = nc2; dr = dr2; it = itn;
+            }
         }
+#undef TR_DECODE
         for (int i = gw * 64 + lane; i < 240 * DM / 8; i += NGW * 64) *(v4u*)(Win_t + (size_t)(6 * WG + 16) * DM + (size_t)i * 8) = (v4u){0u, 0u, 0u, 0u};
         for (int m = gw; m < MT; m += NGW) rms_row_bf16(m < MP ? x_prompt + (size_t)m * DM : x_sample + (size_t)(m - MP) * DM, g_attn, XN + (size_t)m * DM, lane);
         for (int it = gw; it < 4 * DB * PAST; it += NGW) { const int kvi = it / (DB * PAST), rr = it % (DB * PAST), b = rr / PAST, t = rr % PAST;
@@ -664,7 +717,7 @@
     }
 
     if (IN(1)) {
-        pg8::Gemm g{XN, Win_t, MT, NIN, DM}; pg8::StaticOrder S; S.init(MT, NIN, G, bx);
+        pg8::Gemm g{XN, Win_t, MT, NIN, DM}; pg8::StaticOrder S; S.init(MT, NIN, DM, G, bx);
         pg8::EpiIn E{QO, KVB, out, b_forget};
         pg8::gemm_phase<pg8::EpiIn, pg8::StaticOrder, true, true>(lds + RING_OFF, g, S, E);
         if (BOTH(1)) GRID_BAR();
@@ -729,40 +782,63 @@
                 w.z = cvt_pk_bf16(bf_lo(v[j].z) * rr * g1.x, bf_hi(v[j].z) * rr * g1.y); w.w = cvt_pk_bf16(bf_lo(v[j].w) * rr * g1.z, bf_hi(v[j].w) * rr * g1.w);
                 row[64 * j] = w; } }
         { constexpr size_t CH_PER = (size_t)MP * WG / 8, NCH = 4 * CH_PER;
-          for (size_t g = (size_t)gw * 64 + lane; g < NCH; g += (size_t)NGW * 64) { const int kvi = (int)(g / CH_PER); const size_t rem = g % CH_PER;
-              const v4u x = *(const v4u*)(KVB + (size_t)kvi * (KV_STRIDE / 2) + rem * 8);
+          for (size_t g0 = (size_t)gw * 256 + lane; g0 < NCH; g0 += (size_t)NGW * 256) { const int kvi = (int)(g0 / CH_PER); const size_t rem = g0 % CH_PER;
+              const bf16* sp = KVB + (size_t)kvi * (KV_STRIDE / 2) + rem * 8;
               float* dst = out + O_PFK + (size_t)kvi * ((size_t)MP * WG) + (kvi >= 2 ? (size_t)MP * NHG : 0) + rem * 8;
-              *(f32x4*)dst = (f32x4){bf_lo(x.x), bf_hi(x.x), bf_lo(x.y), bf_hi(x.y)}; *(f32x4*)(dst + 4) = (f32x4){bf_lo(x.z), bf_hi(x.z), bf_lo(x.w), bf_hi(x.w)}; } }
+              v4u x[4];
+#pragma unroll
+              for (int e = 0; e < 4; ++e) x[e] = *(const v4u*)(sp + (size_t)e * 512);
+#pragma unroll
+              for (int e = 0; e < 4; ++e) { *(f32x4*)(dst + (size_t)e * 512) = (f32x4){bf_lo(x[e].x), bf_hi(x[e].x), bf_lo(x[e].y), bf_hi(x[e].y)};
+                  *(f32x4*)(dst + (size_t)e * 512 + 4) = (f32x4){bf_lo(x[e].z), bf_hi(x[e].z), bf_lo(x[e].w), bf_hi(x[e].w)}; } } }
         if (BOTH(3)) GRID_BAR();
     }
 
     float* SSQ = (float*)(ctl + CW_SSQ);
     if (IN(4)) {
-        pg8::Gemm g{QO, Wout_t, MT, DM, DM}; pg8::StaticOrder S; S.init(MT, DM, G, bx);
+        pg8::Gemm g{QO, Wout_t, MT, DM, DM}; pg8::StaticOrder S; S.init(MT, DM, DM, G, bx);
         pg8::EpiX2 E{x_prompt, x_sample, XN, SSQ};
         pg8::gemm_phase<pg8::EpiX2, pg8::StaticOrder, true, true>(lds + RING_OFF, g, S, E);
         if (BOTH(4)) GRID_BAR();
     }
 
     if (IN(6)) {
-        pg8::Gemm g{XN, Wgu_t, MT, 2 * DFF, DM}; pg8::StaticOrder S; S.init(MT, 2 * DFF, G, bx);
+#ifndef PROBE_REP6
+#define PROBE_REP6 1
+#endif
+#pragma unroll 1
+        for (int rep = 0; rep < PROBE_REP6; ++rep) {
+        pg8::Gemm g{XN, Wgu_t, MT, 2 * DFF, DM}; pg8::StaticOrder S; S.init(MT, 2 * DFF, DM, G, bx);
         pg8::EpiGlu E{ACT, SSQ};
         pg8::gemm_phase<pg8::EpiGlu, pg8::StaticOrder, true, true>(lds + RING_OFF, g, S, E);
         if (BOTH(6)) GRID_BAR();
+        }
     }
 
     if (IN(7)) {
-        pg8::Gemm g{ACT, Wdn_t, MT, DM, DFF}; pg8::StaticOrder S; S.init(MT, DM, G, bx);
-        pg8::EpiDown E{XN, out};
-        pg8::gemm_phase<pg8::EpiDown, pg8::StaticOrder, true, true>(lds + RING_OFF, g, S, E);
+        pg8::Gemm g{ACT, Wdn_t, MT, DM, DFF}; pg8::DownOrder S; S.init(MP, DM, DFF, G, bx);
+        pg8::EpiDown E{XN, out, PART};
+        pg8::gemm_phase<pg8::EpiDown, pg8::DownOrder, true, true>(lds + RING_OFF, g, S, E);
         if (BOTH(7)) GRID_BAR();
     }
 
     if (IN(8)) {
         for (int m = gw; m < MT; m += NGW) { f32x4* xr = (f32x4*)(out + (size_t)m * DM) + lane; const f32x4* gr = (const f32x4*)g_final + lane;
             f32x4 v[16]; float s = 0.f;
-#pragma unroll
-            for (int j = 0; j < 16; ++j) { v[j] = xr[64 * j]; s += (v[j].x * v[j].x + v[j].y * v[j].y) + (v[j].z * v[j].z + v[j].w * v[j].w); }
+            if (m >= MP && G == 256) {
+                const v2u* x2r = (const v2u*)(XN + (size_t)m * DM) + lane;
+#pragma unroll
+                for (int j = 0; j < 16; ++j) { const v2u x = x2r[64 * j]; v[j] = (f32x4){bf_lo(x.x), bf_hi(x.x), bf_lo(x.y), bf_hi(x.y)}; }
+#pragma unroll 1
+                for (int ks = 0; ks < 8; ++ks) { const f32x4* pr = (const f32x4*)(PART + (size_t)ks * ((size_t)MS * DM) + (size_t)(m - MP) * DM) + lane;
+#pragma unroll
+                    for (int j = 0; j < 16; ++j) v[j] += pr[64 * j]; }
+            } else {
+#pragma unroll
+                for (int j = 0; j < 16; ++j) v[j] = xr[64 * j];
+            }
+#pragma unroll
+            for (int j = 0; j < 16; ++j) s += (v[j].x * v[j].x + v[j].y * v[j].y) + (v[j].z * v[j].z + v[j].w * v[j].w);
             const float rstd = rsqrtf(wave_sum(s) * (1.f / DM) + EPS);
 #pragma unroll
             for (int j = 0; j < 16; ++j) { const f32x4 gg = gr[64 * j]; xr[64 * j] = v[j] * rstd * gg; } }
```
